# Performance work log

Hardware: AMD Instinct MI355X
Metric: run time of the kernel (lower is better)

## Reference

```python
"""One layer of a hybrid autoregressive decoder trunk (post-norm, DeepNorm residual scaling).

Inputs:
  x   (BATCH, SEQ, D_MODEL) float32  residual-stream input (embedding output)
  mem (BATCH, MEM_LEN, D_MODEL) float32  fixed memory tokens
  plus all learned parameters (per-layer tensors carry a leading DEPTH axis).
Output:
  (BATCH, SEQ, D_MODEL) float32

Per layer:
  1. hybrid mixer: one combined input projection of the (post-normed) stream, partitioned into
     an S5 diagonal state-space branch (32 groups of 16 channels, 64-dim complex state per group,
     ZOH, associative scan, Re(C h) + D u, GLU) and a native-sparse-attention branch
     (compressed / selected top-k gathered / sliding-window, each with its own K/V, ALiBi,
     per-head sigmoid branch gates). Each branch is projected to D_MODEL, merged by per-channel
     sigmoid gates, then one output projection. x <- LN(alpha*x + mixer(x)).
  2. 4-head cross-attention into mem. x <- LN(alpha*x + xattn(x, mem)).
  3. SwiGLU FFN. x <- LN(alpha*x + ffn(x)).
"""
import math
import jax, jax.numpy as jnp
from jax import lax
import numpy as np

D_MODEL = 1024
BATCH = 16
SEQ = 2048
DEPTH = 1

MEM_LEN = 256

SSM_WIDTH = 512
SSM_GROUP = 16
SSM_GROUPS = SSM_WIDTH // SSM_GROUP
SSM_STATE = 64
SSM_DT_MIN = 1e-3
SSM_DT_MAX = 1e-1
SSM_EIG_CLIP = -1e-4

N_HEADS = 16
N_KV_HEADS = 4
HEAD_DIM = 64
GQA_GROUP = N_HEADS // N_KV_HEADS
CMP_BLOCK = 32
CMP_STRIDE = 16
CMP_HIDDEN = 256
SLC_BLOCK = 64
SLC_TOP_N = 8
WINDOW = 512
Q_BLOCK = 64
SEL_BIG = 1e9

X_HEADS = 4
X_HEAD_DIM = D_MODEL // X_HEADS

D_FF = 256 * ((8 * D_MODEL + 3 * 256 - 1) // (3 * 256))

DEEPNORM_ALPHA = (2.0 * DEPTH) ** 0.25
DEEPNORM_BETA = (8.0 * DEPTH) ** -0.25
LN_EPS = 1e-5

Q_WIDTH = N_HEADS * HEAD_DIM
KV_WIDTH = 2 * N_KV_HEADS * HEAD_DIM
IN_SPLITS = (SSM_WIDTH, Q_WIDTH, KV_WIDTH, KV_WIDTH, KV_WIDTH, 3 * N_HEADS, 2 * D_MODEL)
IN_WIDTH = sum(IN_SPLITS)


def _layer_norm(x, g, b):
    xf = x.astype(jnp.float32)
    mu = jnp.mean(xf, axis=-1, keepdims=True)
    var = jnp.mean(jnp.square(xf - mu), axis=-1, keepdims=True)
    return ((xf - mu) * lax.rsqrt(var + LN_EPS) * g + b).astype(x.dtype)


def _masked_softmax(s, mask):
    s = jnp.where(mask, s, -jnp.inf)
    m = jnp.max(s, axis=-1, keepdims=True)
    m = jnp.where(jnp.isfinite(m), m, 0.0)
    p = jnp.exp(s - m)
    return p / jnp.maximum(jnp.sum(p, axis=-1, keepdims=True), 1e-30)


def _alibi_slopes():
    h = jnp.arange(1, N_HEADS + 1, dtype=jnp.float32)
    return jnp.exp2(-8.0 * h / N_HEADS)


def _s5_branch(u, a_re, a_im, b_re, b_im, c_re, c_im, d_skip, log_dt, w_glu, b_glu, w_o):
    bsz, L, _ = u.shape
    uf = u.astype(jnp.float32)
    ug = uf.reshape(bsz, L, SSM_GROUPS, SSM_GROUP)
    lam_re = jnp.minimum(a_re.astype(jnp.float32), SSM_EIG_CLIP)
    lam_im = a_im.astype(jnp.float32)
    dt = jnp.exp(log_dt.astype(jnp.float32))[:, None]
    mag = jnp.exp(lam_re * dt)
    lb_re = mag * jnp.cos(lam_im * dt)
    lb_im = mag * jnp.sin(lam_im * dt)
    den = jnp.square(lam_re) + jnp.square(lam_im)
    nr = lb_re - 1.0
    f_re = (nr * lam_re + lb_im * lam_im) / den
    f_im = (lb_im * lam_re - nr * lam_im) / den
    br = b_re.astype(jnp.float32)
    bi = b_im.astype(jnp.float32)
    bb_re = f_re[..., None] * br - f_im[..., None] * bi
    bb_im = f_re[..., None] * bi + f_im[..., None] * br
    bu_re = jnp.einsum('blgc,gnc->blgn', ug, bb_re)
    bu_im = jnp.einsum('blgc,gnc->blgn', ug, bb_im)
    shape_a = (1, L, SSM_GROUPS, SSM_STATE)
    a_seq_re = jnp.broadcast_to(lb_re[None, None], shape_a)
    a_seq_im = jnp.broadcast_to(lb_im[None, None], shape_a)

    def combine(e1, e2):
        a1r, a1i, b1r, b1i = e1
        a2r, a2i, b2r, b2i = e2
        return (a1r * a2r - a1i * a2i,
                a1r * a2i + a1i * a2r,
                a2r * b1r - a2i * b1i + b2r,
                a2r * b1i + a2i * b1r + b2i)

    _, _, h_re, h_im = lax.associative_scan(combine, (a_seq_re, a_seq_im, bu_re, bu_im), axis=1)
    y = (jnp.einsum('blgn,gcn->blgc', h_re, c_re.astype(jnp.float32))
         - jnp.einsum('blgn,gcn->blgc', h_im, c_im.astype(jnp.float32)))
    y = y.reshape(bsz, L, SSM_WIDTH) + d_skip.astype(jnp.float32) * uf
    g = jax.nn.gelu(y)
    y = g * jax.nn.sigmoid(g @ w_glu.astype(jnp.float32) + b_glu.astype(jnp.float32))
    return y.astype(u.dtype) @ w_o


def _nsa_branch(q, kv_cmp, kv_slc, kv_win, gate_logits, cmp_pos, cmp_w1, cmp_b1, cmp_w2, w_o):
    bsz, L = q.shape[0], q.shape[1]
    n_cmp = L // CMP_STRIDE - CMP_BLOCK // CMP_STRIDE + 1
    n_slc = L // SLC_BLOCK
    n_sel = min(SLC_TOP_N, n_slc)
    scale = HEAD_DIM ** -0.5
    slopes = _alibi_slopes().reshape(N_KV_HEADS, GQA_GROUP)

    kv = jnp.moveaxis(kv_cmp, 2, 0)
    chunks = kv.reshape(2, bsz, L // CMP_STRIDE, CMP_STRIDE, N_KV_HEADS, HEAD_DIM)
    blocks = jnp.concatenate([chunks[:, :, r:r + n_cmp] for r in range(CMP_BLOCK // CMP_STRIDE)], axis=3)
    blocks = blocks + cmp_pos[:, None, None, :, None, :]
    flat = jnp.moveaxis(blocks, 3, 4).reshape(2, bsz, n_cmp, N_KV_HEADS, CMP_BLOCK * HEAD_DIM)
    hid = jax.nn.gelu(jnp.einsum('zbnhf,zfe->zbnhe', flat, cmp_w1) + cmp_b1[:, None, None, None, :])
    comp = jnp.einsum('zbnhe,zed->zbnhd', hid, cmp_w2)
    k_c, v_c = comp[0], comp[1]
    cmp_start = jnp.arange(n_cmp) * CMP_STRIDE
    cmp_end = cmp_start + CMP_BLOCK - 1
    slc_start = jnp.arange(n_slc) * SLC_BLOCK
    overlap = ((cmp_start[:, None] < slc_start[None, :] + SLC_BLOCK)
               & (cmp_end[:, None] >= slc_start[None, :])).astype(jnp.float32)

    k_s = kv_slc[:, :, 0].reshape(bsz, n_slc, SLC_BLOCK, N_KV_HEADS, HEAD_DIM).transpose(0, 3, 1, 2, 4)
    v_s = kv_slc[:, :, 1].reshape(bsz, n_slc, SLC_BLOCK, N_KV_HEADS, HEAD_DIM).transpose(0, 3, 1, 2, 4)

    pad = ((0, 0), (WINDOW, 0), (0, 0), (0, 0))
    k_w = jnp.pad(kv_win[:, :, 0], pad)
    v_w = jnp.pad(kv_win[:, :, 1], pad)

    qg = q.reshape(bsz, L, N_KV_HEADS, GQA_GROUP, HEAD_DIM)
    b_idx = jnp.arange(bsz)[:, None, None, None]
    h_idx = jnp.arange(N_KV_HEADS)[None, :, None, None]
    blk = jnp.arange(n_slc)
    in_blk = jnp.arange(SLC_BLOCK)
    win_off = jnp.arange(WINDOW + Q_BLOCK) - WINDOW

    def query_block(c):
        t0 = c * Q_BLOCK
        t = t0 + jnp.arange(Q_BLOCK)
        qc = lax.dynamic_slice_in_dim(qg, t0, Q_BLOCK, axis=1)

        s = jnp.einsum('bqhgd,bnhd->bhgqn', qc, k_c, preferred_element_type=jnp.float32) * scale
        dist = t[:, None] - cmp_end[None, :]
        s = s - slopes[:, :, None, None] * dist
        p_cmp = _masked_softmax(s, dist >= 0)
        o_cmp = jnp.einsum('bhgqn,bnhd->bqhgd', p_cmp, v_c)

        imp = jnp.einsum('bhgqn,nj->bhqj', p_cmp, overlap)
        cur = t // SLC_BLOCK
        forced = (blk[None, :] == 0) | (blk[None, :] == cur[:, None]) | (blk[None, :] == cur[:, None] - 1)
        future = blk[None, :] * SLC_BLOCK > t[:, None]
        imp = jnp.where(forced, SEL_BIG, jnp.where(future, -SEL_BIG, imp))
        _, idx = lax.top_k(imp, n_sel)
        k_sel = k_s[b_idx, h_idx, idx].reshape(bsz, N_KV_HEADS, Q_BLOCK, n_sel * SLC_BLOCK, HEAD_DIM)
        v_sel = v_s[b_idx, h_idx, idx].reshape(bsz, N_KV_HEADS, Q_BLOCK, n_sel * SLC_BLOCK, HEAD_DIM)
        s_pos = (idx[..., None] * SLC_BLOCK + in_blk).reshape(bsz, N_KV_HEADS, Q_BLOCK, n_sel * SLC_BLOCK)
        dist = t[:, None] - s_pos
        s = jnp.einsum('bqhgd,bhqsd->bhgqs', qc, k_sel, preferred_element_type=jnp.float32) * scale
        s = s - slopes[:, :, None, None] * dist[:, :, None]
        p = _masked_softmax(s, (dist >= 0)[:, :, None])
        o_slc = jnp.einsum('bhgqs,bhqsd->bqhgd', p, v_sel)

        k_wc = lax.dynamic_slice_in_dim(k_w, t0, WINDOW + Q_BLOCK, axis=1)
        v_wc = lax.dynamic_slice_in_dim(v_w, t0, WINDOW + Q_BLOCK, axis=1)
        w_pos = t0 + win_off
        dist = t[:, None] - w_pos[None, :]
        mask = (dist >= 0) & (dist < WINDOW) & (w_pos[None, :] >= 0)
        s = jnp.einsum('bqhgd,bkhd->bhgqk', qc, k_wc, preferred_element_type=jnp.float32) * scale
        s = s - slopes[:, :, None, None] * dist
        p = _masked_softmax(s, mask)
        o_win = jnp.einsum('bhgqk,bkhd->bqhgd', p, v_wc)
        return jnp.stack([o_cmp, o_slc, o_win], axis=0).astype(q.dtype)

    o = lax.map(query_block, jnp.arange(L // Q_BLOCK))
    o = jnp.moveaxis(o, 0, 2).reshape(3, bsz, L, N_HEADS, HEAD_DIM)
    g = jax.nn.sigmoid(gate_logits.astype(jnp.float32)).reshape(bsz, L, N_HEADS, 3)
    o = jnp.einsum('zblhd,blhz->blhd', o, g)
    return o.reshape(bsz, L, Q_WIDTH).astype(q.dtype) @ w_o


def _memory_cross_attention(h, mem, w_q, w_kv, w_o):
    bsz, L, _ = h.shape
    m = mem.shape[1]
    q = (h @ w_q).reshape(bsz, L, X_HEADS, X_HEAD_DIM)
    kv = (mem @ w_kv).reshape(bsz, m, 2, X_HEADS, X_HEAD_DIM)
    s = jnp.einsum('blhd,bmhd->bhlm', q, kv[:, :, 0], preferred_element_type=jnp.float32) * (X_HEAD_DIM ** -0.5)
    p = jax.nn.softmax(s, axis=-1)
    o = jnp.einsum('bhlm,bmhd->blhd', p, kv[:, :, 1]).astype(h.dtype)
    return o.reshape(bsz, L, D_MODEL) @ w_o


def _swiglu(h, w_in, w_out):
    gate, up = jnp.split(h @ w_in, 2, axis=-1)
    return (jax.nn.silu(gate) * up) @ w_out


def setup_inputs(seed: int = 0) -> dict:
    key = jax.random.key(seed)
    keys = iter(jax.random.split(key, 40))

    def nrm(shape, std):
        return std * jax.random.normal(next(keys), shape, jnp.float32)

    G, N = SSM_GROUPS, SSM_STATE
    n_idx = jnp.arange(N, dtype=jnp.float32)
    return {
        "x": nrm((BATCH, SEQ, D_MODEL), 1.0),
        "mem": nrm((BATCH, MEM_LEN, D_MODEL), 1.0),
        "ln_emb_g": 1.0 + nrm((D_MODEL,), 0.02),
        "ln_emb_b": nrm((D_MODEL,), 0.02),
        "w_in": nrm((DEPTH, D_MODEL, IN_WIDTH), D_MODEL ** -0.5),
        "ssm_a_re": -0.5 + nrm((DEPTH, G, N), 0.01),
        "ssm_a_im": jnp.pi * n_idx + nrm((DEPTH, G, N), 0.01),
        "ssm_b_re": nrm((DEPTH, G, N, SSM_GROUP), (2.0 * SSM_GROUP) ** -0.5),
        "ssm_b_im": nrm((DEPTH, G, N, SSM_GROUP), (2.0 * SSM_GROUP) ** -0.5),
        "ssm_c_re": nrm((DEPTH, G, SSM_GROUP, N), (2.0 * N) ** -0.5),
        "ssm_c_im": nrm((DEPTH, G, SSM_GROUP, N), (2.0 * N) ** -0.5),
        "ssm_d": nrm((DEPTH, SSM_WIDTH), 1.0),
        "ssm_log_dt": jax.random.uniform(next(keys), (DEPTH, G), jnp.float32,
                                         minval=math.log(SSM_DT_MIN), maxval=math.log(SSM_DT_MAX)),
        "ssm_w_glu": nrm((DEPTH, SSM_WIDTH, SSM_WIDTH), SSM_WIDTH ** -0.5),
        "ssm_b_glu": nrm((DEPTH, SSM_WIDTH), 0.01),
        "ssm_w_out": nrm((DEPTH, SSM_WIDTH, D_MODEL), SSM_WIDTH ** -0.5),
        "cmp_pos": nrm((DEPTH, 2, CMP_BLOCK, HEAD_DIM), 0.02),
        "cmp_w1": nrm((DEPTH, 2, CMP_BLOCK * HEAD_DIM, CMP_HIDDEN), (CMP_BLOCK * HEAD_DIM) ** -0.5),
        "cmp_b1": nrm((DEPTH, 2, CMP_HIDDEN), 0.01),
        "cmp_w2": nrm((DEPTH, 2, CMP_HIDDEN, HEAD_DIM), CMP_HIDDEN ** -0.5),
        "nsa_w_out": nrm((DEPTH, Q_WIDTH, D_MODEL), Q_WIDTH ** -0.5),
        "w_out": nrm((DEPTH, D_MODEL, D_MODEL), DEEPNORM_BETA * D_MODEL ** -0.5),
        "ln1_g": 1.0 + nrm((DEPTH, D_MODEL), 0.02),
        "ln1_b": nrm((DEPTH, D_MODEL), 0.02),
        "xattn_w_q": nrm((DEPTH, D_MODEL, D_MODEL), D_MODEL ** -0.5),
        "xattn_w_kv": nrm((DEPTH, D_MODEL, 2 * D_MODEL), D_MODEL ** -0.5),
        "xattn_w_o": nrm((DEPTH, D_MODEL, D_MODEL), DEEPNORM_BETA * D_MODEL ** -0.5),
        "ln2_g": 1.0 + nrm((DEPTH, D_MODEL), 0.02),
        "ln2_b": nrm((DEPTH, D_MODEL), 0.02),
        "ffn_w_in": nrm((DEPTH, D_MODEL, 2 * D_FF), D_MODEL ** -0.5),
        "ffn_w_out": nrm((DEPTH, D_FF, D_MODEL), DEEPNORM_BETA * D_FF ** -0.5),
        "ln3_g": 1.0 + nrm((DEPTH, D_MODEL), 0.02),
        "ln3_b": nrm((DEPTH, D_MODEL), 0.02),
    }


def reference(x, mem, ln_emb_g, ln_emb_b, w_in, ssm_a_re, ssm_a_im, ssm_b_re, ssm_b_im,
              ssm_c_re, ssm_c_im, ssm_d, ssm_log_dt, ssm_w_glu, ssm_b_glu, ssm_w_out,
              cmp_pos, cmp_w1, cmp_b1, cmp_w2, nsa_w_out, w_out, ln1_g, ln1_b,
              xattn_w_q, xattn_w_kv, xattn_w_o, ln2_g, ln2_b,
              ffn_w_in, ffn_w_out, ln3_g, ln3_b):
    bsz, L, _ = x.shape
    cuts = np.cumsum(IN_SPLITS)[:-1].tolist()
    h = _layer_norm(x, ln_emb_g, ln_emb_b)
    for l in range(DEPTH):
        z = h @ w_in[l]
        u, q, kv_c, kv_s, kv_w, g_nsa, g_mix = jnp.split(z, cuts, axis=-1)
        y_ssm = _s5_branch(u, ssm_a_re[l], ssm_a_im[l], ssm_b_re[l], ssm_b_im[l],
                           ssm_c_re[l], ssm_c_im[l], ssm_d[l], ssm_log_dt[l],
                           ssm_w_glu[l], ssm_b_glu[l], ssm_w_out[l])
        kv_shape = (bsz, L, 2, N_KV_HEADS, HEAD_DIM)
        y_nsa = _nsa_branch(q.reshape(bsz, L, N_HEADS, HEAD_DIM), kv_c.reshape(kv_shape),
                            kv_s.reshape(kv_shape), kv_w.reshape(kv_shape), g_nsa,
                            cmp_pos[l], cmp_w1[l], cmp_b1[l], cmp_w2[l], nsa_w_out[l])
        gate_ssm, gate_nsa = jnp.split(jax.nn.sigmoid(g_mix), 2, axis=-1)
        mixed = (gate_ssm * y_ssm + gate_nsa * y_nsa) @ w_out[l]
        h = _layer_norm(DEEPNORM_ALPHA * h + mixed, ln1_g[l], ln1_b[l])
        h = _layer_norm(DEEPNORM_ALPHA * h + _memory_cross_attention(h, mem, xattn_w_q[l], xattn_w_kv[l], xattn_w_o[l]),
                        ln2_g[l], ln2_b[l])
        h = _layer_norm(DEEPNORM_ALPHA * h + _swiglu(h, ffn_w_in[l], ffn_w_out[l]), ln3_g[l], ln3_b[l])
    return h
```

## Files before the change

kernel.hip:

```cpp
#include <hip/hip_runtime.h>
#include <hip/hip_cooperative_groups.h>
#include <cstdio>
#include <cstdint>
namespace cg = cooperative_groups;

typedef unsigned short bf16_t;
typedef short bf16x8 __attribute__((ext_vector_type(8)));
typedef float f32x4 __attribute__((ext_vector_type(4)));
typedef unsigned u32x4 __attribute__((ext_vector_type(4)));
typedef unsigned u32x2 __attribute__((ext_vector_type(2)));
#define DEV __device__ __forceinline__

constexpr int T_ = 32768, L_ = 2048;
constexpr float LOG2E = 1.4426950408889634f;
constexpr float ALPHA = 1.189207115002721f;
constexpr float LN_EPS = 1e-5f;
constexpr float NEG = -1e30f;
constexpr int LDS_BYTES = 81920;
constexpr size_t MiB = 1048576;

constexpr size_t O_WIN_T = 0;
constexpr size_t O_WGLU_T = O_WIN_T + 5376ull * 1024 * 2;
constexpr size_t O_WSOUT_T = O_WGLU_T + 512ull * 512 * 2;
constexpr size_t O_W1_T = O_WSOUT_T + 1024ull * 512 * 2;
constexpr size_t O_W2_T = O_W1_T + 2ull * 256 * 2048 * 2;
constexpr size_t O_WNOUT_T = O_W2_T + 2ull * 128 * 256 * 2;
constexpr size_t O_WOUT_T = O_WNOUT_T + 2 * MiB;
constexpr size_t O_WXQ_T = O_WOUT_T + 2 * MiB;
constexpr size_t O_WXKV_T = O_WXQ_T + 2 * MiB;
constexpr size_t O_WXO_T = O_WXKV_T + 4 * MiB;
constexpr size_t O_WFIN_T = O_WXO_T + 2 * MiB;
constexpr size_t O_WFOUT_T = O_WFIN_T + 5632ull * 1024 * 2;
constexpr size_t O_BT1 = O_WFOUT_T + 1024ull * 2816 * 2;
constexpr size_t O_MTW = O_BT1 + 4 * MiB;
constexpr size_t O_KC = O_MTW + 20 * MiB;
constexpr size_t O_VCT = O_KC + 1 * MiB;
constexpr size_t O_GN = O_VCT + 1 * MiB;
constexpr size_t O_ST0 = O_GN + 6 * MiB;
constexpr size_t O_ST1 = O_ST0 + 262144;
constexpr size_t O_ST2 = O_ST1 + 262144;
constexpr size_t O_BIAS2 = O_ST2 + 262144;
constexpr size_t O_BPART = O_BIAS2 + 4096;
constexpr size_t O_BAR = O_BPART + 32768;
constexpr size_t O_A = 76 * MiB;
constexpr size_t O_KVC = O_A;
constexpr size_t O_KS = O_A + 32 * MiB;
constexpr size_t O_VST = O_A + 48 * MiB;
constexpr size_t O_KW = O_A + 64 * MiB;
constexpr size_t O_VWT = O_A + 80 * MiB;
constexpr size_t O_GB = O_A + 96 * MiB;
constexpr size_t O_MIXIN = O_A;
constexpr size_t O_MEMB = O_A + 64 * MiB;
constexpr size_t O_XK = O_A + 72 * MiB;
constexpr size_t O_XVT = O_A + 80 * MiB;
constexpr size_t O_V2 = O_A;
constexpr size_t O_B = O_A + 128 * MiB;
constexpr size_t O_SS = O_B;
constexpr size_t O_HID = O_B + 16 * MiB;
constexpr size_t O_Y = O_B + 64 * MiB;
constexpr size_t O_GM = O_Y;
constexpr size_t O_V1 = O_Y;
constexpr size_t O_X = O_Y + 128 * MiB;
constexpr size_t O_QB = O_X;
constexpr size_t O_UH = O_X + 64 * MiB;
constexpr size_t O_YS = O_X + 64 * MiB;
constexpr size_t O_FB = O_Y;
constexpr size_t WS_NEED = O_X + 104 * MiB;
static_assert(O_BAR + 16384 <= O_A, "F region overflow");

struct P {
    const float* in[33];
    float* out;
    unsigned char* ws;
    int ph_lo, ph_hi, coop, pad;
};

DEV int get_tid() { int t = threadIdx.x; asm volatile("" : "+v"(t)); return t; }
DEV int get_bid() { int t = blockIdx.x; asm volatile("" : "+s"(t)); return t; }
typedef __bf16 bf2_t __attribute__((ext_vector_type(2)));
typedef float f32x2_t __attribute__((ext_vector_type(2)));
DEV unsigned cvt_pk_bf16(float lo, float hi) { const f32x2_t f = {lo, hi}; const bf2_t r = __builtin_convertvector(f, bf2_t); return __builtin_bit_cast(unsigned, r); }
DEV bf16_t f2bf(float v) { return (bf16_t)(cvt_pk_bf16(v, 0.f) & 0xffffu); }
DEV float bf2f(unsigned v) { return __uint_as_float(v << 16); }
DEV float bflo(unsigned w) { return __uint_as_float(w << 16); }
DEV float bfhi(unsigned w) { return __uint_as_float(w & 0xffff0000u); }
DEV float fexp2(float x) { return __builtin_amdgcn_exp2f(x); }
DEV float frcp(float x) { return __builtin_amdgcn_rcpf(x); }
DEV float sigmoidf_(float x) { return frcp(1.f + fexp2(-x * LOG2E)); }
DEV float gelu_tanh(float x) { const float u = 0.7978845608028654f * (x + 0.044715f * x * x * x); return x * frcp(1.f + fexp2(-2.f * LOG2E * u)); }
DEV void st_bf4(bf16_t* p, float a, float b, float c, float d) { u32x2 w; w.x = cvt_pk_bf16(a, b); w.y = cvt_pk_bf16(c, d); *(u32x2*)p = w; }
DEV f32x4 ld_bf4(const bf16_t* p) { const u32x2 w = *(const u32x2*)p; return (f32x4){bflo(w.x), bfhi(w.x), bflo(w.y), bfhi(w.y)}; }
DEV float wred_sum(float v) {
#pragma unroll
    for (int o = 32; o >= 1; o >>= 1) v += __shfl_xor(v, o);
    return v;
}

DEV void ln_pass(const float* src, const float* g, const float* b, bf16_t* dstb, float* stats, float* dstf) {
    const int lane = get_tid() & 63, wid = get_tid() >> 6;
    const int nw = gridDim.x * 4;
    for (int row = get_bid() * 4 + wid; row < T_; row += nw) {
        const f32x4* p = (const f32x4*)(src + (size_t)row * 1024);
        f32x4 v[4];
#pragma unroll
        for (int i = 0; i < 4; ++i) v[i] = p[lane + 64 * i];
        float s = 0.f;
#pragma unroll
        for (int i = 0; i < 4; ++i) s += (v[i][0] + v[i][1]) + (v[i][2] + v[i][3]);
        s = wred_sum(s);
        const float mu = s * (1.f / 1024.f);
        float q = 0.f;
#pragma unroll
        for (int i = 0; i < 4; ++i) { const f32x4 d = v[i] - mu; q += (d[0] * d[0] + d[1] * d[1]) + (d[2] * d[2] + d[3] * d[3]); }
        q = wred_sum(q);
        const float rstd = 1.0f / sqrtf(q * (1.f / 1024.f) + LN_EPS);
        if (stats && lane == 0) { stats[row * 2] = mu; stats[row * 2 + 1] = rstd; }
#pragma unroll
        for (int i = 0; i < 4; ++i) {
            const int col = (lane + 64 * i) * 4;
            const f32x4 gg = *(const f32x4*)(g + col), bb = *(const f32x4*)(b + col);
            const f32x4 y = (v[i] - mu) * rstd * gg + bb;
            if (dstb) st_bf4(dstb + (size_t)row * 1024 + col, y[0], y[1], y[2], y[3]);
            if (dstf) *(f32x4*)(dstf + (size_t)row * 1024 + col) = y;
        }
    }
}

DEV int colmap(int mode, int n) {
    if (mode == 0) return n;
    if (mode == 1) return n < 3072 ? n : (n < 5120 ? n + 48 : (n < 5168 ? n - 5120 + 3072 : -1));
    if (mode == 2) { const int blk = n >> 5, r = n & 31; return r < 16 ? blk * 16 + r : 2816 + blk * 16 + (r - 16); }
    return n < 64 ? n : -1;
}
DEV void conv_job(const float* src, int ldsrc, int K, int N, bf16_t* dst, int mode, unsigned char* lds, int& cursor) {
    const int tid = get_tid(), lane = tid & 63, gw = get_bid() * 4 + (tid >> 6), nw = gridDim.x * 4;
    const int kb = K / 32, nitem = (N / 64) * kb;
    for (int t = (gw + nw - (cursor % nw)) % nw; t < nitem; t += nw) {
        const int k0 = (t % kb) * 32, n = (t / kb) * 64 + lane;
        const int sc = colmap(mode, n);
        float e[32];
#pragma unroll
        for (int r = 0; r < 32; ++r) e[r] = sc >= 0 ? src[(size_t)(k0 + r) * ldsrc + sc] : 0.f;
#pragma unroll
        for (int q = 0; q < 4; ++q) { u32x4 w; w.x = cvt_pk_bf16(e[8 * q], e[8 * q + 1]); w.y = cvt_pk_bf16(e[8 * q + 2], e[8 * q + 3]); w.z = cvt_pk_bf16(e[8 * q + 4], e[8 * q + 5]); w.w = cvt_pk_bf16(e[8 * q + 6], e[8 * q + 7]);
            *(u32x4*)(dst + (size_t)n * K + k0 + 8 * q) = w; }
    }
    cursor += nitem;
}

struct SsmIn { const float *a_re, *a_im, *b_re, *b_im, *c_re, *c_im, *log_dt; };
DEV void lb_pow(const SsmIn& s, int g, int n, float p, float& re, float& im) {
    const float lre = fminf(s.a_re[g * 64 + n], -1e-4f), lim = s.a_im[g * 64 + n], dt = expf(s.log_dt[g]);
    const float mag = expf(lre * dt * p); float sn, cs; sincosf(lim * dt * p, &sn, &cs);
    re = mag * cs; im = mag * sn;
}
DEV void bbar(const SsmIn& s, int g, int n, int c, float& re, float& im) {
    const float lre = fminf(s.a_re[g * 64 + n], -1e-4f), lim = s.a_im[g * 64 + n], dt = expf(s.log_dt[g]);
    const float mag = expf(lre * dt); float sn, cs; sincosf(lim * dt, &sn, &cs);
    const float sh = sinf(0.5f * lim * dt);
    const float nr = expm1f(lre * dt) - mag * 2.f * sh * sh, lbi = mag * sn;
    const float den = lre * lre + lim * lim;
    const float fre = (nr * lre + lbi * lim) / den, fim = (lbi * lre - nr * lim) / den;
    const float br = s.b_re[(g * 64 + n) * 16 + c], bi = s.b_im[(g * 64 + n) * 16 + c];
    re = fre * br - fim * bi; im = fre * bi + fim * br;
}
DEV void ssm_prep(const SsmIn& s, bf16_t* BT1, bf16_t* MTW, unsigned char* lds) {
    const int tid = get_tid();
    float* pw = (float*)lds;
    float* bb = pw + 33 * 128;
    float* cc = bb + 2048;
    float* fn = cc + 2048;
    float* km = fn + 128;
    for (int job = get_bid(); job < 512; job += gridDim.x) {
        const int g = job >> 4, pt = job & 15;
        __syncthreads();
        for (int e = tid; e < 33 * 64; e += 256) { float pr, pi; lb_pow(s, g, e & 63, (float)(e >> 6), pr, pi); pw[e * 2] = pr; pw[e * 2 + 1] = pi; }
        if (tid < 64) {
            const int n = tid;
            const float lre = fminf(s.a_re[g * 64 + n], -1e-4f), lim = s.a_im[g * 64 + n], dt = expf(s.log_dt[g]);
            const float mag = expf(lre * dt); float sn, cs; sincosf(lim * dt, &sn, &cs);
            const float sh = sinf(0.5f * lim * dt);
            const float nr = expm1f(lre * dt) - mag * 2.f * sh * sh, lbi = mag * sn;
            const float den = lre * lre + lim * lim;
            fn[n * 2] = (nr * lre + lbi * lim) / den; fn[n * 2 + 1] = (lbi * lre - nr * lim) / den;
        }
        for (int e = tid; e < 1024; e += 256) { const int c = e >> 6, n = e & 63; cc[e * 2] = s.c_re[(g * 16 + c) * 64 + n]; cc[e * 2 + 1] = s.c_im[(g * 16 + c) * 64 + n]; }
        __syncthreads();
        for (int e = tid; e < 1024; e += 256) { const int n = e >> 4; const float fre = fn[n * 2], fim = fn[n * 2 + 1];
            const float br = s.b_re[(g * 64) * 16 + e], bi = s.b_im[(g * 64) * 16 + e];
            bb[e * 2] = fre * br - fim * bi; bb[e * 2 + 1] = fre * bi + fim * br; }
        __syncthreads();
        for (int i = tid; i < 4096; i += 256) { const int e = pt * 4096 + i, nn = e >> 9, kk = e & 511, n = nn & 63, sidx = kk >> 4, c = kk & 15;
            const float pr = pw[((31 - sidx) * 64 + n) * 2], pi = pw[((31 - sidx) * 64 + n) * 2 + 1], br = bb[(n * 16 + c) * 2], bi = bb[(n * 16 + c) * 2 + 1];
            BT1[(size_t)g * 65536 + e] = f2bf((nn >> 6) ? (pr * bi + pi * br) : (pr * br - pi * bi)); }
        for (int i = tid; i < 4096; i += 256) { const int e = pt * 4096 + i, nn = e & 127, r = e >> 7, n = nn & 63, tau = r >> 4, c = r & 15;
            const float pr = pw[((tau + 1) * 64 + n) * 2], pi = pw[((tau + 1) * 64 + n) * 2 + 1], cr = cc[(c * 64 + n) * 2], ci = cc[(c * 64 + n) * 2 + 1];
            MTW[((size_t)g * 512 + r) * 640 + 512 + nn] = f2bf((nn >> 6) ? -(cr * pi + ci * pr) : (cr * pr - ci * pi)); }
        for (int i = tid; i < 32 * 512; i += 256) { const int r = pt * 32 + (i >> 9), kk = i & 511; if ((kk >> 4) > (r >> 4)) MTW[((size_t)g * 512 + r) * 640 + kk] = 0; }
        for (int dd = 0; dd < 2; ++dd) { const int d = 2 * pt + dd, c = tid >> 4, c2 = tid & 15; float acc = 0.f;
            for (int n = 0; n < 64; ++n) { const float cr = cc[(c * 64 + n) * 2], ci = cc[(c * 64 + n) * 2 + 1], pr = pw[(d * 64 + n) * 2], pi = pw[(d * 64 + n) * 2 + 1];
                const float xr = cr * pr - ci * pi, xi = cr * pi + ci * pr; acc += xr * bb[(n * 16 + c2) * 2] - xi * bb[(n * 16 + c2) * 2 + 1]; }
            km[dd * 256 + tid] = acc; }
        __syncthreads();
        for (int dd = 0; dd < 2; ++dd) { const int d = 2 * pt + dd; const bf16_t v = f2bf(km[dd * 256 + tid]); const int c = tid >> 4, c2 = tid & 15;
            for (int sidx = 0; sidx + d < 32; ++sidx) MTW[((size_t)g * 512 + (sidx + d) * 16 + c) * 640 + sidx * 16 + c2] = v; }
    }
    __syncthreads();
}
DEV void ssm_scan(const SsmIn& s, const float* SS, bf16_t* UH) {
    for (int idx = get_bid() * 256 + get_tid(); idx < 32768; idx += gridDim.x * 256) {
        const int n = idx & 63, b = (idx >> 6) & 15, g = idx >> 10;
        float ar, ai; lb_pow(s, g, n, 32.f, ar, ai);
        float hr = 0.f, hi = 0.f;
        const size_t row0 = (size_t)(g * 16 + b) * 64;
#pragma unroll 8
        for (int k = 0; k < 64; ++k) {
            UH[(row0 + k) * 640 + 512 + n] = f2bf(hr); UH[(row0 + k) * 640 + 576 + n] = f2bf(hi);
            const float sr = SS[(row0 + k) * 128 + n], si = SS[(row0 + k) * 128 + 64 + n];
            const float nr = ar * hr - ai * hi + sr, ni = ar * hi + ai * hr + si;
            hr = nr; hi = ni;
        }
    }
}

struct GemmP { const bf16_t* A; const bf16_t* Bt; int lda, ldb, MT, NT, KT, nbatch; };
#define GLAS __attribute__((address_space(3)))
template <int WM, class Addr, class Epi>
DEV void gemm_run(const GemmP p, const Addr ad, const Epi epi, unsigned char* lds_) {
    constexpr int TM = 32 * WM, ABYTES = TM * 64, STAGE = ABYTES + 8192, NST = (WM == 4) ? 4 : 3, NLA = WM / 2, NL = NLA + 2;
    GLAS unsigned char* lds = (GLAS unsigned char*)lds_;
    const int tid = get_tid(), lane = tid & 63, wid = __builtin_amdgcn_readfirstlane(tid >> 6), wr = wid >> 1, wc = wid & 1, l15 = lane & 15, quad = lane >> 4;
    const int G = gridDim.x;
    const int nx = (G % 8 == 0) ? 8 : 1, x = get_bid() % nx, jx = get_bid() / nx, stride = G / nx;
    const int MTT = p.MT / (WM / 4);
    const int SRtot = (p.nbatch * MTT) / 8, per = 8 * p.NT, KT = p.KT * 2;
    int offA[NLA], offB[2];
#pragma unroll
    for (int i = 0; i < NLA; ++i) { const int slot = (wid + 4 * i) * 64 + lane, row = slot >> 2, c = (slot & 3) ^ ((row >> 2) & 3); offA[i] = row * p.lda + c * 8; }
#pragma unroll
    for (int i = 0; i < 2; ++i) { const int slot = (wid + 4 * i) * 64 + lane, row = slot >> 2, c = (slot & 3) ^ ((row >> 2) & 3); offB[i] = row * p.ldb + c * 8; }
    const int swz = ((quad ^ (l15 >> 2)) & 3) * 16;
    const int aoff = (wr * (WM * 16) + l15) * 64 + swz, boff = ABYTES + (wc * 64 + l15) * 64 + swz;
    int ls = jx, lkt = 0; const bf16_t* lA = nullptr; const bf16_t* lB = nullptr; bool lvalid;
#define GEMM_DECODE_L() do { const int q_ = ls / per, rem_ = ls % per, sr_ = x + nx * q_; lvalid = sr_ < SRtot; if (lvalid) { const int R_ = sr_ * 8 + (rem_ & 7), b_ = R_ / MTT; \
        lA = p.A + ad.a_off(b_) + (size_t)((R_ % MTT) * TM) * p.lda; lB = p.Bt + ad.b_off(b_) + (size_t)((rem_ >> 3) * 128) * p.ldb; } } while (0)
#define GEMM_ISSUE(stg) do { _Pragma("unroll") for (int i_ = 0; i_ < NLA; ++i_) \
        __builtin_amdgcn_global_load_lds((const unsigned*)(lA + offA[i_] + lkt * 32), (GLAS unsigned*)(lds + (stg) * STAGE + (wid + 4 * i_) * 1024), 16, 0, 0); \
        _Pragma("unroll") for (int i_ = 0; i_ < 2; ++i_) \
        __builtin_amdgcn_global_load_lds((const unsigned*)(lB + offB[i_] + lkt * 32), (GLAS unsigned*)(lds + (stg) * STAGE + ABYTES + (wid + 4 * i_) * 1024), 16, 0, 0); \
        ++issued; if (++lkt == KT) { lkt = 0; ls += stride; GEMM_DECODE_L(); } } while (0)
    GEMM_DECODE_L();
    int issued = 0;
    asm volatile("s_waitcnt vmcnt(0)" ::: "memory");
    __syncthreads();
#pragma unroll 1
    for (int t = 0; t < NST - 1; ++t) if (lvalid) GEMM_ISSUE(t);
    f32x4 acc[WM][4];
#pragma unroll
    for (int i = 0; i < WM; ++i)
#pragma unroll
        for (int j = 0; j < 4; ++j) acc[i][j] = (f32x4){0.f, 0.f, 0.f, 0.f};
    int cs = jx, ckt = 0, cst = 0; bool drain = false;
#pragma unroll 1
    for (int it = 0; it < issued; ++it) {
        const int y = issued - it - 1;
        if (drain || y == 0) asm volatile("s_waitcnt vmcnt(0)" ::: "memory");
        else if (WM == 4) { if (y == 1) asm volatile("s_waitcnt vmcnt(4)" ::: "memory"); else asm volatile("s_waitcnt vmcnt(8)" ::: "memory"); }
        else asm volatile("s_waitcnt vmcnt(6)" ::: "memory");
        drain = false;
        __builtin_amdgcn_s_barrier();
        asm volatile("" ::: "memory");
        { const int nst = cst == 0 ? NST - 1 : cst - 1;
          if (lvalid) GEMM_ISSUE(nst); }
        asm volatile("" ::: "memory");
        const GLAS unsigned char* st = lds + cst * STAGE;
        cst = cst + 1 == NST ? 0 : cst + 1;
        bf16x8 af[WM], bfr[4];
#pragma unroll
        for (int i = 0; i < 4; ++i) bfr[i] = *(const GLAS bf16x8*)(st + boff + i * 1024);
#pragma unroll
        for (int i = 0; i < WM; ++i) af[i] = *(const GLAS bf16x8*)(st + aoff + i * 1024);
#pragma unroll
        for (int mi = 0; mi < WM; ++mi)
#pragma unroll
            for (int ni = 0; ni < 4; ++ni) acc[mi][ni] = __builtin_amdgcn_mfma_f32_16x16x32_bf16(bfr[ni], af[mi], acc[mi][ni], 0, 0, 0);
        if (++ckt == KT) {
            const int q_ = cs / per, rem_ = cs % per, R_ = (x + nx * q_) * 8 + (rem_ & 7);
#pragma unroll
            for (int h = 0; h < WM / 4; ++h)
                epi(reinterpret_cast<const f32x4 (&)[4][4]>(acc[4 * h]), R_ / MTT, (R_ % MTT) * TM + wr * (WM * 16) + h * 64, (rem_ >> 3) * 128 + wc * 64, l15, quad);
#pragma unroll
            for (int i = 0; i < WM; ++i)
#pragma unroll
                for (int j = 0; j < 4; ++j) acc[i][j] = (f32x4){0.f, 0.f, 0.f, 0.f};
            ckt = 0; cs += stride; drain = true;
        }
    }
    asm volatile("s_waitcnt vmcnt(0) lgkmcnt(0)" ::: "memory");
    __syncthreads();
#undef GEMM_DECODE_L
#undef GEMM_ISSUE
}
struct AddrNone { DEV size_t a_off(int) const { return 0; } DEV size_t b_off(int) const { return 0; } };
struct AddrStride { size_t as, bs; DEV size_t a_off(int b) const { return as * b; } DEV size_t b_off(int b) const { return bs * b; } };
struct AddrCmp1 { DEV size_t a_off(int b) const { return (size_t)b * 2048 * 64; } DEV size_t b_off(int b) const { return (size_t)((b >> 2) & 1) * 256 * 2048; } };
struct AddrCmp2 { DEV size_t a_off(int b) const { return (size_t)b * 128 * 256; } DEV size_t b_off(int b) const { return (size_t)((b >> 2) & 1) * 128 * 256; } };

#define EPI_ARGS const f32x4 (&acc)[4][4], int batch, int m0, int n0, int l15, int quad
struct EpiIn {
    bf16_t *UH, *Qb, *KVC, *KS, *VST, *KW, *VWT, *GM; float* GN;
    DEV void operator()(EPI_ARGS) const {
#pragma unroll
        for (int mi = 0; mi < 4; ++mi) {
            const int t = m0 + mi * 16 + l15, b = t >> 11, tt = t & 2047;
#pragma unroll
            for (int ni = 0; ni < 4; ++ni) {
                const f32x4 v = acc[mi][ni];
                const int c = n0 + ni * 16 + quad * 4;
                if (n0 < 512) {
                    const int g = c >> 4;
                    st_bf4(UH + ((size_t)((g * 16 + b) * 64 + (tt >> 5))) * 640 + (tt & 31) * 16 + (c & 15), v[0], v[1], v[2], v[3]);
                } else if (n0 < 1536) {
                    const float sc = 0.125f * LOG2E;
                    st_bf4(Qb + (size_t)t * 1024 + (c - 512), v[0] * sc, v[1] * sc, v[2] * sc, v[3] * sc);
                } else if (n0 < 2048) {
                    const int cc = c - 1536, z = cc >> 8, h = (cc >> 6) & 3, d = cc & 63;
                    st_bf4(KVC + ((size_t)(((b * 2 + z) * 4 + h) * 2048 + tt)) * 64 + d, v[0], v[1], v[2], v[3]);
                } else if (n0 < 3072) {
                    const int cc = (c - 2048) & 511, isw = (c - 2048) >> 9, h = (cc >> 6) & 3, d = cc & 63;
                    if (cc < 256) st_bf4((isw ? KW : KS) + ((size_t)((b * 4 + h) * 2048 + tt)) * 64 + d, v[0], v[1], v[2], v[3]);
                    else { bf16_t* o = (isw ? VWT : VST) + ((size_t)((b * 4 + h) * 64 + d)) * 2048 + tt;
#pragma unroll
                        for (int i = 0; i < 4; ++i) o[(size_t)i * 2048] = f2bf(v[i]); }
                } else if (n0 < 5120) {
                    st_bf4(GM + (size_t)t * 2048 + (c - 3072), sigmoidf_(v[0]), sigmoidf_(v[1]), sigmoidf_(v[2]), sigmoidf_(v[3]));
                } else {
                    const int cc = c - 5120;
                    if (cc < 48) *(f32x4*)(GN + (size_t)t * 48 + cc) = (f32x4){sigmoidf_(v[0]), sigmoidf_(v[1]), sigmoidf_(v[2]), sigmoidf_(v[3])};
                }
            }
        }
    }
};
struct EpiXkv {
    bf16_t *XK, *XVT;
    DEV void operator()(EPI_ARGS) const {
#pragma unroll
        for (int mi = 0; mi < 4; ++mi) {
            const int r = m0 + mi * 16 + l15, b = r >> 8, m = r & 255;
#pragma unroll
            for (int ni = 0; ni < 4; ++ni) {
                const f32x4 v = acc[mi][ni]; const int c = n0 + ni * 16 + quad * 4;
                if (n0 < 1024) st_bf4(XK + (size_t)r * 1024 + c, v[0], v[1], v[2], v[3]);
                else { const int cc = c - 1024, h = cc >> 8, d = cc & 255; bf16_t* o = XVT + ((size_t)((b * 4 + h) * 256 + d)) * 256 + m;
#pragma unroll
                    for (int i = 0; i < 4; ++i) o[i * 256] = f2bf(v[i]); }
            }
        }
    }
};
struct EpiSsmA { float* SS;
    DEV void operator()(EPI_ARGS) const {
#pragma unroll
        for (int mi = 0; mi < 4; ++mi)
#pragma unroll
            for (int ni = 0; ni < 4; ++ni) *(f32x4*)(SS + ((size_t)batch * 1024 + m0 + mi * 16 + l15) * 128 + n0 + ni * 16 + quad * 4) = acc[mi][ni];
    }
};
struct EpiCmp1 { bf16_t* HID; const float* bias2;
    DEV void operator()(EPI_ARGS) const {
        const int z = (batch >> 2) & 1;
#pragma unroll
        for (int ni = 0; ni < 4; ++ni) {
            const int c = n0 + ni * 16 + quad * 4; const f32x4 bv = *(const f32x4*)(bias2 + z * 256 + c);
#pragma unroll
            for (int mi = 0; mi < 4; ++mi) { const f32x4 v = acc[mi][ni] + bv;
                st_bf4(HID + ((size_t)batch * 128 + m0 + mi * 16 + l15) * 256 + c, gelu_tanh(v[0]), gelu_tanh(v[1]), gelu_tanh(v[2]), gelu_tanh(v[3])); }
        }
    }
};
struct EpiCmp2 { bf16_t *KC, *VCT;
    DEV void operator()(EPI_ARGS) const {
        if (n0 >= 64) return;
        const int z = (batch >> 2) & 1, bh = (batch >> 3) * 4 + (batch & 3);
#pragma unroll
        for (int mi = 0; mi < 4; ++mi) { const int r = m0 + mi * 16 + l15;
#pragma unroll
            for (int ni = 0; ni < 4; ++ni) { const f32x4 v = acc[mi][ni]; const int c = n0 + ni * 16 + quad * 4;
                if (z == 0) st_bf4(KC + ((size_t)bh * 128 + r) * 64 + c, v[0], v[1], v[2], v[3]);
                else {
#pragma unroll
                    for (int i = 0; i < 4; ++i) VCT[((size_t)bh * 64 + c + i) * 128 + r] = f2bf(v[i]); } } }
    }
};
struct EpiSsmB { const bf16_t* UH; const float* dskip; bf16_t* GB;
    DEV void operator()(EPI_ARGS) const {
#pragma unroll
        for (int mi = 0; mi < 4; ++mi) { const int r = m0 + mi * 16 + l15, b = r >> 6, k = r & 63;
#pragma unroll
            for (int ni = 0; ni < 4; ++ni) { const int col = n0 + ni * 16 + quad * 4, tau = col >> 4, c = col & 15;
                const f32x4 u = ld_bf4(UH + ((size_t)batch * 1024 + r) * 640 + col);
                const f32x4 dv = *(const f32x4*)(dskip + batch * 16 + c);
                const f32x4 y = acc[mi][ni] + dv * u;
                st_bf4(GB + ((size_t)(b * 2048 + k * 32 + tau)) * 512 + batch * 16 + c, gelu_tanh(y[0]), gelu_tanh(y[1]), gelu_tanh(y[2]), gelu_tanh(y[3])); } }
    }
};
struct EpiGlu { const bf16_t* GB; const float* bglu; bf16_t* YS;
    DEV void operator()(EPI_ARGS) const {
#pragma unroll
        for (int ni = 0; ni < 4; ++ni) { const int c = n0 + ni * 16 + quad * 4; const f32x4 bv = *(const f32x4*)(bglu + c);
#pragma unroll
            for (int mi = 0; mi < 4; ++mi) { const size_t o = (size_t)(m0 + mi * 16 + l15) * 512 + c; const f32x4 g = ld_bf4(GB + o); const f32x4 v = acc[mi][ni] + bv;
                st_bf4(YS + o, g[0] * sigmoidf_(v[0]), g[1] * sigmoidf_(v[1]), g[2] * sigmoidf_(v[2]), g[3] * sigmoidf_(v[3])); } }
    }
};
struct EpiSout { const bf16_t* GM; bf16_t* P1;
    DEV void operator()(EPI_ARGS) const {
#pragma unroll
        for (int mi = 0; mi < 4; ++mi) { const size_t t = m0 + mi * 16 + l15;
#pragma unroll
            for (int ni = 0; ni < 4; ++ni) { const int c = n0 + ni * 16 + quad * 4; const f32x4 g = ld_bf4(GM + t * 2048 + c); const f32x4 v = acc[mi][ni] * g;
                st_bf4(P1 + t * 1024 + c, v[0], v[1], v[2], v[3]); } }
    }
};
struct EpiNout { const bf16_t* GM; const bf16_t* P1; bf16_t* MIX;
    DEV void operator()(EPI_ARGS) const {
#pragma unroll
        for (int mi = 0; mi < 4; ++mi) { const size_t t = m0 + mi * 16 + l15;
#pragma unroll
            for (int ni = 0; ni < 4; ++ni) { const int c = n0 + ni * 16 + quad * 4; const f32x4 g = ld_bf4(GM + t * 2048 + 1024 + c); const f32x4 v = acc[mi][ni] * g + ld_bf4(P1 + t * 1024 + c);
                st_bf4(MIX + t * 1024 + c, v[0], v[1], v[2], v[3]); } }
    }
};
struct EpiRes { const float* src; const float* stats; const float* g; const float* b; float* dst;
    DEV void operator()(EPI_ARGS) const {
#pragma unroll
        for (int mi = 0; mi < 4; ++mi) { const size_t t = m0 + mi * 16 + l15; const float mu = stats[t * 2], rs = stats[t * 2 + 1];
#pragma unroll
            for (int ni = 0; ni < 4; ++ni) { const int c = n0 + ni * 16 + quad * 4;
                const f32x4 xv = *(const f32x4*)(src + t * 1024 + c), gg = *(const f32x4*)(g + c), bb = *(const f32x4*)(b + c);
                *(f32x4*)(dst + t * 1024 + c) = ((xv - mu) * rs * gg + bb) * ALPHA + acc[mi][ni]; } }
    }
};
struct EpiScaleBf { bf16_t* O; int ldc; float sc;
    DEV void operator()(EPI_ARGS) const {
#pragma unroll
        for (int mi = 0; mi < 4; ++mi)
#pragma unroll
            for (int ni = 0; ni < 4; ++ni) { const f32x4 v = acc[mi][ni] * sc; st_bf4(O + (size_t)(m0 + mi * 16 + l15) * ldc + n0 + ni * 16 + quad * 4, v[0], v[1], v[2], v[3]); }
    }
};
struct EpiFfnIn { bf16_t* FB;
    DEV void operator()(EPI_ARGS) const {
#pragma unroll
        for (int mi = 0; mi < 4; ++mi) { const size_t t = m0 + mi * 16 + l15;
#pragma unroll
            for (int pp = 0; pp < 2; ++pp) { const f32x4 ga = acc[mi][2 * pp], up = acc[mi][2 * pp + 1]; const int j = (n0 + pp * 32) / 2 + quad * 4;
                st_bf4(FB + t * 2816 + j, ga[0] * sigmoidf_(ga[0]) * up[0], ga[1] * sigmoidf_(ga[1]) * up[1], ga[2] * sigmoidf_(ga[2]) * up[2], ga[3] * sigmoidf_(ga[3]) * up[3]); } }
    }
};

DEV float qmax(float v) { v = fmaxf(v, __shfl_xor(v, 16)); return fmaxf(v, __shfl_xor(v, 32)); }
DEV float qsum(float v) { v += __shfl_xor(v, 16); return v + __shfl_xor(v, 32); }
DEV bf16x8 pack_p(const f32x4& a, const f32x4& b) { u32x4 w; w.x = cvt_pk_bf16(a[0], a[1]); w.y = cvt_pk_bf16(a[2], a[3]); w.z = cvt_pk_bf16(b[0], b[1]); w.w = cvt_pk_bf16(b[2], b[3]); return __builtin_bit_cast(bf16x8, w); }
DEV void st_vt(unsigned char* rowbase, int e, const u32x4& v) {
    const int grp = e >> 2, ep = e & 3, a = ep >> 1, qp = (ep & 1) * 2;
    unsigned char* o = rowbase + grp * 64 + (qp * 8 + a * 4) * 2;
    *(u32x2*)o = (u32x2){v.x, v.y}; *(u32x2*)(o + 16) = (u32x2){v.z, v.w};
}

struct NsaCtx { const bf16_t *Qb, *KC, *VCT, *KS, *VST, *KW, *VWT; const float* GN; bf16_t* ON; };
constexpr float MINIT = -1e20f;

template <int MODE, bool BOUND>
DEV void nsa_tile(const unsigned char* Kl, const unsigned char* Vl, const bf16x8 (&Qf)[2][2], f32x4 (&O)[2][4], float (&m)[2], float (&l)[2],
                  const float (&slope)[2], int dist0, bool sel, int l15, int quad) {
    const float d0f = (float)dist0;
#pragma unroll
    for (int g = 0; g < 2; ++g) {
        f32x4 S[4];
#pragma unroll
        for (int kt = 0; kt < 4; ++kt) { S[kt] = (f32x4){0.f, 0.f, 0.f, 0.f};
#pragma unroll
            for (int ks = 0; ks < 2; ++ks) { const bf16x8 kf = *(const bf16x8*)(Kl + (kt * 16 + l15) * 144 + ks * 64 + quad * 16); S[kt] = __builtin_amdgcn_mfma_f32_16x16x32_bf16(kf, Qf[g][ks], S[kt], 0, 0, 0); } }
        float base = -slope[g] * d0f;
        if (MODE == 0) base = sel ? base : NEG;
        float tmax = NEG;
#pragma unroll
        for (int kt = 0; kt < 4; ++kt)
#pragma unroll
            for (int i = 0; i < 4; ++i) { const int cc = 16 * kt + i;
                float s = fmaf(slope[g], (float)cc, S[kt][i] + base);
                if (BOUND) { bool v = cc <= dist0; if (MODE == 1) v = v && (cc > dist0 - 512); s = v ? s : NEG; }
                S[kt][i] = s; tmax = fmaxf(tmax, s); }
        tmax = qmax(tmax);
        const float mnew = fmaxf(m[g], tmax), alpha = fexp2(m[g] - mnew);
        float rs = 0.f;
#pragma unroll
        for (int kt = 0; kt < 4; ++kt)
#pragma unroll
            for (int i = 0; i < 4; ++i) { const float pv = fexp2(S[kt][i] - mnew); S[kt][i] = pv; rs += pv; }
        rs = qsum(rs);
        l[g] = l[g] * alpha + rs; m[g] = mnew;
        const bf16x8 P0 = pack_p(S[0], S[1]), P1 = pack_p(S[2], S[3]);
#pragma unroll
        for (int dt = 0; dt < 4; ++dt) { O[g][dt] = O[g][dt] * alpha;
            const bf16x8 v0 = *(const bf16x8*)(Vl + (dt * 16 + l15) * 144 + quad * 16), v1 = *(const bf16x8*)(Vl + (dt * 16 + l15) * 144 + 64 + quad * 16);
            O[g][dt] = __builtin_amdgcn_mfma_f32_16x16x32_bf16(v0, P0, O[g][dt], 0, 0, 0);
            O[g][dt] = __builtin_amdgcn_mfma_f32_16x16x32_bf16(v1, P1, O[g][dt], 0, 0, 0); }
    }
}

template <int MODE>
DEV void nsa_tiles(unsigned char* lds, const bf16_t* Kg, const bf16_t* VTg, unsigned tilemask, unsigned wmask, unsigned qmask, int jb0, int jb1,
                   const bf16x8 (&Qf)[2][2], f32x4 (&O)[2][4], float (&m)[2], float (&l)[2], const float (&slope)[2], int tq, int l15, int quad) {
    const int tid = get_tid();
    const int prow = tid >> 3, pe = tid & 7;
    unsigned rem = tilemask;
    int j = __builtin_ctz(rem); rem &= rem - 1;
    u32x4 rk[2], rv[2];
#pragma unroll
    for (int i = 0; i < 2; ++i) { rk[i] = *(const u32x4*)(Kg + (size_t)(64 * j + prow + 32 * i) * 64 + pe * 8); rv[i] = *(const u32x4*)(VTg + (size_t)(prow + 32 * i) * 2048 + 64 * j + pe * 8); }
    int cur = 0;
#pragma unroll
    for (int i = 0; i < 2; ++i) { *(u32x4*)(lds + (prow + 32 * i) * 144 + pe * 16) = rk[i]; st_vt(lds + 9216 + (prow + 32 * i) * 144, pe, rv[i]); }
    __syncthreads();
    for (;;) {
        int jn = -1;
        if (rem) { jn = __builtin_ctz(rem); rem &= rem - 1;
#pragma unroll
            for (int i = 0; i < 2; ++i) { rk[i] = *(const u32x4*)(Kg + (size_t)(64 * jn + prow + 32 * i) * 64 + pe * 8); rv[i] = *(const u32x4*)(VTg + (size_t)(prow + 32 * i) * 2048 + 64 * jn + pe * 8); } }
        const unsigned char* st = lds + cur * 18432;
        if (MODE == 1 || ((wmask >> j) & 1u)) {
            const int dist0 = tq - 64 * j - 4 * quad; const bool sel = (qmask >> j) & 1u;
            if (j == jb0 || j == jb1) nsa_tile<MODE, true>(st, st + 9216, Qf, O, m, l, slope, dist0, sel, l15, quad);
            else nsa_tile<MODE, false>(st, st + 9216, Qf, O, m, l, slope, dist0, sel, l15, quad);
        }
        if (jn >= 0) { unsigned char* sn = lds + (cur ^ 1) * 18432;
#pragma unroll
            for (int i = 0; i < 2; ++i) { *(u32x4*)(sn + (prow + 32 * i) * 144 + pe * 16) = rk[i]; st_vt(sn + 9216 + (prow + 32 * i) * 144, pe, rv[i]); } }
        __syncthreads();
        if (jn < 0) break;
        j = jn; cur ^= 1;
    }
}

DEV void nsa_unit(const NsaCtx& c, int b, int hkv, int qb32, unsigned char* lds) {
    const int tid = get_tid(), lane = tid & 63, wid = tid >> 6, l15 = lane & 15, quad = lane >> 4;
    const int qs = wid & 1, hp = wid >> 1;
    const int tq = qb32 * 32 + qs * 16 + l15, cur = qb32 >> 1;
    const size_t trow = (size_t)b * 2048 + tq;
    const int head0 = hkv * 4 + hp * 2;
    const float* gnp = c.GN + trow * 48 + head0 * 3;
    unsigned char* stash = lds + 36864 + wid * 4096;
    float* xch = (float*)(lds + 53248);
    unsigned* smask = (unsigned*)(lds + 69632);
    const int bh = b * 4 + hkv;
    {
        const bf16_t* Kg = c.KC + (size_t)bh * 128 * 64; const bf16_t* Vg = c.VCT + (size_t)bh * 64 * 128;
#pragma unroll
        for (int i = 0; i < 4; ++i) { const int pc = tid + 256 * i;
            *(u32x4*)(lds + (pc >> 3) * 144 + (pc & 7) * 16) = *(const u32x4*)(Kg + pc * 8);
            st_vt(lds + 18432 + (pc >> 4) * 272, pc & 15, *(const u32x4*)(Vg + pc * 8)); }
    }
    __syncthreads();
    const int nkt = (2 * qb32) / 16 + 1;
    float Mx[8], Sm[8];
#pragma unroll
    for (int kt = 0; kt < 8; ++kt) { Mx[kt] = NEG; Sm[kt] = 0.f; }
#ifdef NSA_NO_CMP
    for (int g = 0; g < 0; ++g) {
#else
#pragma unroll 1
    for (int g = 0; g < 2; ++g) {
#endif
        bf16x8 Qg[2];
#pragma unroll
        for (int ks = 0; ks < 2; ++ks) Qg[ks] = *(const bf16x8*)(c.Qb + trow * 1024 + (head0 + g) * 64 + ks * 32 + quad * 8);
        const float slope_g = exp2f(-0.5f * (float)(head0 + g + 1)) * LOG2E;
        f32x4 S[8];
#pragma unroll
        for (int kt = 0; kt < 8; ++kt) { S[kt] = (f32x4){0.f, 0.f, 0.f, 0.f};
            if (kt < nkt) {
#pragma unroll
                for (int ks = 0; ks < 2; ++ks) { const bf16x8 kf = *(const bf16x8*)(lds + (kt * 16 + l15) * 144 + ks * 64 + quad * 16); S[kt] = __builtin_amdgcn_mfma_f32_16x16x32_bf16(kf, Qg[ks], S[kt], 0, 0, 0); } } }
        float mx = NEG;
        const int d0 = tq - 31 - 64 * quad; const float base = -slope_g * (float)d0;
#pragma unroll
        for (int kt = 0; kt < 8; ++kt)
#pragma unroll
            for (int i = 0; i < 4; ++i) { const int cc = 256 * kt + 16 * i; const float s = (kt < nkt && cc <= d0) ? fmaf(slope_g, (float)cc, S[kt][i] + base) : NEG; S[kt][i] = s; mx = fmaxf(mx, s); }
        mx = qmax(mx);
        float ls = 0.f;
#pragma unroll
        for (int kt = 0; kt < 8; ++kt)
#pragma unroll
            for (int i = 0; i < 4; ++i) ls += S[kt][i] > -1e29f ? fexp2(S[kt][i] - mx) : 0.f;
        ls = qsum(ls);
        const float lcl = fmaxf(ls, 1e-30f), lg = __log2f(lcl) + mx;
        float x3[8];
#pragma unroll
        for (int kt = 0; kt < 8; ++kt) {
#pragma unroll
            for (int i = 0; i < 4; ++i) S[kt][i] = S[kt][i] > -1e29f ? S[kt][i] - lg : NEG;
            x3[kt] = __shfl(S[kt][3], (lane + 48) & 63);
        }
#pragma unroll
        for (int kt = 0; kt < 8; ++kt) {
            const float nb = quad >= 1 ? x3[kt] : (kt >= 1 ? x3[kt >= 1 ? kt - 1 : 0] : NEG);
            const float tm = fmaxf(fmaxf(fmaxf(S[kt][0], S[kt][1]), fmaxf(S[kt][2], S[kt][3])), nb);
            const float nm = fmaxf(Mx[kt], tm);
            Sm[kt] = Sm[kt] * fexp2(Mx[kt] - nm) + fexp2(S[kt][0] - nm) + fexp2(S[kt][1] - nm) + fexp2(S[kt][2] - nm) + fexp2(S[kt][3] - nm) + fexp2(nb - nm);
            Mx[kt] = nm;
        }
        const float gate0 = gnp[g * 3];
        f32x4 Oc[4];
#pragma unroll
        for (int dt = 0; dt < 4; ++dt) Oc[dt] = (f32x4){0.f, 0.f, 0.f, 0.f};
#pragma unroll
        for (int k2 = 0; k2 < 4; ++k2) {
            if (2 * k2 < nkt) {
                f32x4 pa, pb;
#pragma unroll
                for (int i = 0; i < 4; ++i) { pa[i] = fexp2(S[2 * k2][i]); pb[i] = fexp2(S[2 * k2 + 1][i]); }
                const bf16x8 pf = pack_p(pa, pb);
#pragma unroll
                for (int dt = 0; dt < 4; ++dt) { const bf16x8 vf = *(const bf16x8*)(lds + 18432 + (dt * 16 + l15) * 272 + k2 * 64 + quad * 16); Oc[dt] = __builtin_amdgcn_mfma_f32_16x16x32_bf16(vf, pf, Oc[dt], 0, 0, 0); }
            }
        }
#pragma unroll
        for (int dt = 0; dt < 4; ++dt) { const f32x4 v = Oc[dt] * gate0; u32x2 w; w.x = cvt_pk_bf16(v[0], v[1]); w.y = cvt_pk_bf16(v[2], v[3]); *(u32x2*)(stash + ((g * 4 + dt) * 64 + lane) * 8) = w; }
    }
    unsigned qmask;
    if (cur < 8) qmask = (2u << cur) - 1u;
    if (cur >= 8) {
#pragma unroll
        for (int kt = 0; kt < 8; ++kt) { xch[(wid * 16 + kt) * 64 + lane] = Mx[kt]; xch[(wid * 16 + 8 + kt) * 64 + lane] = Sm[kt]; }
    }
    __syncthreads();
    if (cur >= 8) {
        float v[8];
#pragma unroll
        for (int kt = 0; kt < 8; ++kt) {
            const float m2 = xch[((wid ^ 2) * 16 + kt) * 64 + lane], s2 = xch[((wid ^ 2) * 16 + 8 + kt) * 64 + lane];
            const float mm = fmaxf(Mx[kt], m2), ss = Sm[kt] * fexp2(Mx[kt] - mm) + s2 * fexp2(m2 - mm);
            const int jb = 4 * kt + quad; v[kt] = (jb >= 1 && jb <= cur - 2) ? mm + __log2f(ss) : -3e38f; }
        qmask = 1u | (1u << cur) | (1u << (cur - 1));
        for (int r = 0; r < 5; ++r) {
            float bv = v[0]; int bj = quad;
#pragma unroll
            for (int kt = 1; kt < 8; ++kt) if (v[kt] > bv) { bv = v[kt]; bj = 4 * kt + quad; }
#pragma unroll
            for (int o = 16; o <= 32; o <<= 1) { const float ov = __shfl_xor(bv, o); const int oj = __shfl_xor(bj, o); if (ov > bv || (ov == bv && oj < bj)) { bv = ov; bj = oj; } }
            qmask |= 1u << bj;
#pragma unroll
            for (int kt = 0; kt < 8; ++kt) if (4 * kt + quad == bj) v[kt] = -3.2e38f;
        }
    }
    unsigned wmask = qmask;
#pragma unroll
    for (int o = 1; o <= 8; o <<= 1) wmask |= __shfl_xor(wmask, o);
    if (lane == 0) smask[wid] = wmask;
    __syncthreads();
    const unsigned umask = smask[0] | smask[1] | smask[2] | smask[3];
    bf16x8 Qf[2][2]; float slope[2];
#pragma unroll
    for (int g = 0; g < 2; ++g) {
#pragma unroll
        for (int ks = 0; ks < 2; ++ks) Qf[g][ks] = *(const bf16x8*)(c.Qb + trow * 1024 + (head0 + g) * 64 + ks * 32 + quad * 8);
        slope[g] = exp2f(-0.5f * (float)(head0 + g + 1)) * LOG2E;
    }
    f32x4 O[2][4]; float m[2], l[2];
#pragma unroll
    for (int g = 0; g < 2; ++g) { m[g] = MINIT; l[g] = 0.f;
#pragma unroll
        for (int dt = 0; dt < 4; ++dt) O[g][dt] = (f32x4){0.f, 0.f, 0.f, 0.f}; }
#ifndef NSA_NO_SLC
    nsa_tiles<0>(lds, c.KS + (size_t)bh * 2048 * 64, c.VST + (size_t)bh * 64 * 2048, umask, wmask, qmask, cur, cur, Qf, O, m, l, slope, tq, l15, quad);
#endif
#pragma unroll
    for (int g = 0; g < 2; ++g) { const float sc = gnp[g * 3 + 1] / fmaxf(l[g], 1e-30f);
#pragma unroll
        for (int dt = 0; dt < 4; ++dt) { u32x2* sp = (u32x2*)(stash + ((g * 4 + dt) * 64 + lane) * 8); const u32x2 w = *sp;
            const f32x4 v = O[g][dt] * sc + (f32x4){bflo(w.x), bfhi(w.x), bflo(w.y), bfhi(w.y)};
            u32x2 w2; w2.x = cvt_pk_bf16(v[0], v[1]); w2.y = cvt_pk_bf16(v[2], v[3]); *sp = w2;
            O[g][dt] = (f32x4){0.f, 0.f, 0.f, 0.f}; }
        m[g] = MINIT; l[g] = 0.f; }
    const int t0 = qb32 * 32;
    const int jlo = t0 >= 511 ? (t0 - 511) >> 6 : 0;
    const unsigned winmask = ((2u << cur) - 1u) & ~((1u << jlo) - 1u);
#ifndef NSA_NO_WIN
    nsa_tiles<1>(lds, c.KW + (size_t)bh * 2048 * 64, c.VWT + (size_t)bh * 64 * 2048, winmask, 0u, 0u, cur, jlo, Qf, O, m, l, slope, tq, l15, quad);
#endif
#pragma unroll
    for (int g = 0; g < 2; ++g) { const float sc = gnp[g * 3 + 2] / fmaxf(l[g], 1e-30f);
#pragma unroll
        for (int dt = 0; dt < 4; ++dt) { const u32x2 w = *(const u32x2*)(stash + ((g * 4 + dt) * 64 + lane) * 8);
            const f32x4 v = O[g][dt] * sc + (f32x4){bflo(w.x), bfhi(w.x), bflo(w.y), bfhi(w.y)};
            st_bf4(c.ON + trow * 1024 + (head0 + g) * 64 + dt * 16 + quad * 4, v[0], v[1], v[2], v[3]); } }
}

DEV void xattn_unit(const bf16_t* Qx, const bf16_t* XK, const bf16_t* XVT, bf16_t* OX, int b, int h, int qblk, unsigned char* lds) {
    const int tid = get_tid(), lane = tid & 63, wid = tid >> 6, l15 = lane & 15, quad = lane >> 4;
    const size_t trow = (size_t)b * 2048 + qblk * 64 + wid * 16 + l15;
    bf16x8 Qf[8];
#pragma unroll
    for (int ks = 0; ks < 8; ++ks) Qf[ks] = *(const bf16x8*)(Qx + trow * 1024 + h * 256 + ks * 32 + quad * 8);
    f32x4 O[16];
#pragma unroll
    for (int dt = 0; dt < 16; ++dt) O[dt] = (f32x4){0.f, 0.f, 0.f, 0.f};
    float m = NEG, l = 0.f;
    const bf16_t* Kg = XK + (size_t)b * 256 * 1024 + h * 256;
    const bf16_t* Vg = XVT + (size_t)(b * 4 + h) * 256 * 256;
    u32x4 rk[4], rv[4];
#pragma unroll
    for (int i = 0; i < 4; ++i) { const int pc = tid + 256 * i; rk[i] = *(const u32x4*)(Kg + (size_t)(pc >> 5) * 1024 + (pc & 31) * 8); rv[i] = *(const u32x4*)(Vg + (size_t)(pc >> 2) * 256 + (pc & 3) * 8); }
#pragma unroll
    for (int i = 0; i < 4; ++i) { const int pc = tid + 256 * i; *(u32x4*)(lds + (pc >> 5) * 528 + (pc & 31) * 16) = rk[i]; st_vt(lds + 16896 + (pc >> 2) * 80, pc & 3, rv[i]); }
    __syncthreads();
    for (int j = 0; j < 8; ++j) {
        const bool more = j + 1 < 8;
        if (more) {
#pragma unroll
            for (int i = 0; i < 4; ++i) { const int pc = tid + 256 * i; rk[i] = *(const u32x4*)(Kg + (size_t)(32 * (j + 1) + (pc >> 5)) * 1024 + (pc & 31) * 8); rv[i] = *(const u32x4*)(Vg + (size_t)(pc >> 2) * 256 + 32 * (j + 1) + (pc & 3) * 8); } }
        const unsigned char* st = lds + (j & 1) * 37376;
        f32x4 S[2];
#pragma unroll
        for (int kt = 0; kt < 2; ++kt) { S[kt] = (f32x4){0.f, 0.f, 0.f, 0.f};
#pragma unroll
            for (int ks = 0; ks < 8; ++ks) { const bf16x8 kf = *(const bf16x8*)(st + (kt * 16 + l15) * 528 + ks * 64 + quad * 16); S[kt] = __builtin_amdgcn_mfma_f32_16x16x32_bf16(kf, Qf[ks], S[kt], 0, 0, 0); } }
        float tmax = fmaxf(fmaxf(fmaxf(S[0][0], S[0][1]), fmaxf(S[0][2], S[0][3])), fmaxf(fmaxf(S[1][0], S[1][1]), fmaxf(S[1][2], S[1][3])));
        tmax = qmax(tmax);
        const float mnew = fmaxf(m, tmax), alpha = fexp2(m - mnew);
        float rs = 0.f;
#pragma unroll
        for (int kt = 0; kt < 2; ++kt)
#pragma unroll
            for (int i = 0; i < 4; ++i) { const float pv = fexp2(S[kt][i] - mnew); S[kt][i] = pv; rs += pv; }
        rs = qsum(rs); l = l * alpha + rs; m = mnew;
        const bf16x8 pf = pack_p(S[0], S[1]);
#pragma unroll
        for (int dt = 0; dt < 16; ++dt) { O[dt] = O[dt] * alpha; const bf16x8 vf = *(const bf16x8*)(st + 16896 + (dt * 16 + l15) * 80 + quad * 16); O[dt] = __builtin_amdgcn_mfma_f32_16x16x32_bf16(vf, pf, O[dt], 0, 0, 0); }
        if (more) { unsigned char* sn = lds + ((j + 1) & 1) * 37376;
#pragma unroll
            for (int i = 0; i < 4; ++i) { const int pc = tid + 256 * i; *(u32x4*)(sn + (pc >> 5) * 528 + (pc & 31) * 16) = rk[i]; st_vt(sn + 16896 + (pc >> 2) * 80, pc & 3, rv[i]); } }
        __syncthreads();
    }
    const float inv = 1.0f / l;
#pragma unroll
    for (int dt = 0; dt < 16; ++dt) { const f32x4 v = O[dt] * inv; st_bf4(OX + trow * 1024 + h * 256 + dt * 16 + quad * 4, v[0], v[1], v[2], v[3]); }
}


#define XB_TMO      128
#define XB_XCNT(j)  (256  + 64 * (j))
#define XB_XSUB(j)  (1280 + 64 * (j))
#define XB_XGEN(j)  (2304 + 64 * (j))
#define XB_TOP      3328
#define XB_TOPGEN   3392
#define XCD_BAR_WORDS 3456
#define XB_SPIN_CAP (1u << 18)
#define LAS __attribute__((address_space(3)))
DEV unsigned xb_ld(unsigned* p)              { return __hip_atomic_load(p, __ATOMIC_RELAXED, __HIP_MEMORY_SCOPE_AGENT); }
DEV unsigned xb_add(unsigned* p, unsigned v) { return __hip_atomic_fetch_add(p, v, __ATOMIC_RELAXED, __HIP_MEMORY_SCOPE_AGENT); }
DEV unsigned xb_xcc_id() { return (unsigned)__builtin_amdgcn_s_getreg((3 << 11) | 20) & 0xFu; }
#define XB_SPIN(cond, bar) do { unsigned _sp = 0; while (cond) { __builtin_amdgcn_s_sleep(1); \
    if ((++_sp & 255u) == 0u) { if (xb_ld(&(bar)[XB_TMO])) break; if (_sp > XB_SPIN_CAP) { atomicAdd(&(bar)[XB_TMO], 1u); break; } } } } while (0)
struct XcdBarrier { unsigned* bar; unsigned x; volatile LAS unsigned* st; };
DEV XcdBarrier xcd_barrier_post(unsigned* bar, volatile LAS unsigned* st) {
    XcdBarrier b; b.bar = bar; b.x = xb_xcc_id(); b.st = st;
    if (threadIdx.x == 0) (void)xb_add(&bar[XB_XCNT(b.x)], 1u);
    return b;
}
DEV void xcd_barrier_complete(unsigned* bar, unsigned x, unsigned& nloc, unsigned& nx) {
    const unsigned G = gridDim.x * gridDim.y * gridDim.z;
    unsigned sum, cnt, mine, sp = 0u;
    for (;;) {
        sum = 0u; cnt = 0u; mine = 0u;
#pragma unroll
        for (unsigned j = 0; j < 16; ++j) { const unsigned c = xb_ld(&bar[XB_XCNT(j)]); sum += c; cnt += (c > 0u) ? 1u : 0u; mine = (j == x) ? c : mine; }
        if (sum == G) break;
        __builtin_amdgcn_s_sleep(1);
        if ((++sp & 255u) == 0u) { if (xb_ld(&bar[XB_TMO])) break; if (sp > XB_SPIN_CAP) { atomicAdd(&bar[XB_TMO], 1u); break; } }
    }
    nloc = mine > 0u ? mine : 1u; nx = cnt > 0u ? cnt : 1u;
}
DEV void xcd_barrier(const XcdBarrier& b) {
    asm volatile("s_waitcnt vmcnt(0)" ::: "memory");
    __syncthreads();
    if (threadIdx.x == 0) {
        unsigned* bar = b.bar;
        __builtin_amdgcn_s_waitcnt(0);
        unsigned nloc = b.st[0], nx = b.st[1];
        if (nloc == 0u) { xcd_barrier_complete(bar, b.x, nloc, nx); b.st[0] = nloc; b.st[1] = nx; }
        const unsigned old = xb_add(&bar[XB_XSUB(b.x)], 1u);
        const unsigned gen = old / nloc;
        if (old + 1u == (gen + 1u) * nloc) {
            __builtin_amdgcn_fence(__ATOMIC_RELEASE, "agent");
            asm volatile("s_waitcnt vmcnt(0)" ::: "memory");
            const unsigned og = xb_add(&bar[XB_TOP], 1u);
            const unsigned tg = og / nx;
            if (og + 1u == (tg + 1u) * nx) xb_add(&bar[XB_TOPGEN], 1u);
            else XB_SPIN(xb_ld(&bar[XB_TOPGEN]) == tg, bar);
            __builtin_amdgcn_fence(__ATOMIC_ACQUIRE, "agent");
            xb_add(&bar[XB_XGEN(b.x)], 1u);
            asm volatile("s_waitcnt vmcnt(0)" ::: "memory");
        } else {
            XB_SPIN(xb_ld(&bar[XB_XGEN(b.x)]) == gen, bar);
            __builtin_amdgcn_fence(__ATOMIC_ACQUIRE, "agent");
            asm volatile("s_waitcnt vmcnt(0)" ::: "memory");
        }
    }
    __syncthreads();
}

constexpr int NPHASE = 17;
__global__ void __launch_bounds__(256, 2) fwd_kernel(P p) {
    extern __shared__ __attribute__((aligned(16))) unsigned char lds[];
#define WSB(off) ((bf16_t*)(ws + (off)))
#define WSF(off) ((float*)(ws + (off)))
    volatile LAS unsigned* bst = (volatile LAS unsigned*)(LAS unsigned char*)(lds + LDS_BYTES - 16);
    if (threadIdx.x == 0) { bst[0] = 0u; bst[1] = 0u; }
    __syncthreads();
    XcdBarrier gbar; gbar.bar = (unsigned*)(p.ws + O_BAR); gbar.x = 0; gbar.st = bst;
    if (p.coop) gbar = xcd_barrier_post((unsigned*)(p.ws + O_BAR), bst);
    const SsmIn sin_{p.in[5], p.in[6], p.in[7], p.in[8], p.in[9], p.in[10], p.in[12]};
    for (int ph = p.ph_lo; ph < p.ph_hi; ++ph) {
        size_t zoff = 0; asm volatile("" : "+s"(zoff)); unsigned char* ws = p.ws + zoff;
        switch (ph) {
#ifdef ONLY_PHASE
        default: break;
#define CASE(k) case (k): if ((k) != ONLY_PHASE) break; else
#else
#define CASE(k) case (k):
#endif
        CASE(0) {
            const int tid = get_tid();
            ln_pass(p.in[0], p.in[2], p.in[3], WSB(O_B), WSF(O_ST0), nullptr);
            int cur = 0;
            conv_job(p.in[4], 5168, 1024, 5376, WSB(O_WIN_T), 1, lds, cur);
            conv_job(p.in[13], 512, 512, 512, WSB(O_WGLU_T), 0, lds, cur);
            conv_job(p.in[15], 1024, 512, 1024, WSB(O_WSOUT_T), 0, lds, cur);
            conv_job(p.in[17], 256, 2048, 256, WSB(O_W1_T), 0, lds, cur);
            conv_job(p.in[17] + 2048 * 256, 256, 2048, 256, WSB(O_W1_T) + 256 * 2048, 0, lds, cur);
            conv_job(p.in[19], 64, 256, 128, WSB(O_W2_T), 3, lds, cur);
            conv_job(p.in[19] + 256 * 64, 64, 256, 128, WSB(O_W2_T) + 128 * 256, 3, lds, cur);
            conv_job(p.in[20], 1024, 1024, 1024, WSB(O_WNOUT_T), 0, lds, cur);
            conv_job(p.in[21], 1024, 1024, 1024, WSB(O_WOUT_T), 0, lds, cur);
            conv_job(p.in[24], 1024, 1024, 1024, WSB(O_WXQ_T), 0, lds, cur);
            conv_job(p.in[25], 2048, 1024, 2048, WSB(O_WXKV_T), 0, lds, cur);
            conv_job(p.in[26], 1024, 1024, 1024, WSB(O_WXO_T), 0, lds, cur);
            conv_job(p.in[29], 5632, 1024, 5632, WSB(O_WFIN_T), 2, lds, cur);
            conv_job(p.in[30], 1024, 2816, 1024, WSB(O_WFOUT_T), 0, lds, cur);
            for (int it = get_bid(); it < 128; it += gridDim.x) {
                const int z = it >> 6, ec = (it >> 4) & 3, fc = it & 15, e = ec * 64 + (tid & 63), fg = tid >> 6;
                float a = 0.f;
#pragma unroll 8
                for (int f = fc * 128 + fg * 32; f < fc * 128 + fg * 32 + 32; ++f) a += p.in[16][z * 2048 + f] * p.in[17][((size_t)z * 2048 + f) * 256 + e];
                float* red = (float*)lds;
                __syncthreads(); red[tid] = a; __syncthreads();
                if (tid < 64) WSF(O_BPART)[(z * 16 + fc) * 256 + e] = red[tid] + red[tid + 64] + red[tid + 128] + red[tid + 192];
                __syncthreads();
            }
            ssm_prep(sin_, WSB(O_BT1), WSB(O_MTW), lds);
        } break;
        CASE(1) {
            if (get_bid() == 0) { for (int e = get_tid(); e < 512; e += 256) { float a = p.in[18][e]; for (int fc = 0; fc < 16; ++fc) a += WSF(O_BPART)[((e >> 8) * 16 + fc) * 256 + (e & 255)]; WSF(O_BIAS2)[e] = a; } }
            { const GemmP g{WSB(O_B), WSB(O_WIN_T), 1024, 1024, 256, 42, 16, 1};
              const EpiIn e{WSB(O_UH), WSB(O_QB), WSB(O_KVC), WSB(O_KS), WSB(O_VST), WSB(O_KW), WSB(O_VWT), WSB(O_GM), WSF(O_GN)};
              gemm_run<8>(g, AddrNone{}, e, lds); }
        } break;
        CASE(2) {
            { const GemmP g{WSB(O_KVC), WSB(O_W1_T), 1024, 2048, 1, 2, 32, 128};
              const EpiCmp1 e{WSB(O_HID), WSF(O_BIAS2)};
              gemm_run<4>(g, AddrCmp1{}, e, lds); }
            { const GemmP g{WSB(O_UH), WSB(O_BT1), 640, 512, 8, 1, 8, 32};
              const EpiSsmA e{WSF(O_SS)};
              gemm_run<8>(g, AddrStride{1024ull * 640, 128ull * 512}, e, lds); }
        } break;
        CASE(3) {
            ssm_scan(sin_, WSF(O_SS), WSB(O_UH));
            { const GemmP g{WSB(O_HID), WSB(O_W2_T), 256, 256, 1, 1, 4, 128};
              const EpiCmp2 e{WSB(O_KC), WSB(O_VCT)};
              gemm_run<4>(g, AddrCmp2{}, e, lds); }
        } break;
        CASE(4) {
            const NsaCtx c{WSB(O_QB), WSB(O_KC), WSB(O_VCT), WSB(O_KS), WSB(O_VST), WSB(O_KW), WSB(O_VWT), WSF(O_GN), WSB(O_B)};
            const int G = gridDim.x;
            for (int i = 0;; ++i) {
                const int u = (i & 1) ? i * G + (G - 1 - get_bid()) : i * G + get_bid();
                if (i * G >= 4096) break;
                if (u < 4096) { const int qb32 = 63 - (u >> 6), bh = u & 63; nsa_unit(c, bh >> 2, bh & 3, qb32, lds); }
                __syncthreads();
            }
            { const GemmP g{WSB(O_UH), WSB(O_MTW), 640, 640, 8, 4, 10, 32};
              const EpiSsmB e{WSB(O_UH), p.in[11], WSB(O_GB)};
              gemm_run<8>(g, AddrStride{1024ull * 640, 512ull * 640}, e, lds); }
        } break;
        CASE(5) { const GemmP g{WSB(O_GB), WSB(O_WGLU_T), 512, 512, 256, 4, 8, 1}; const EpiGlu e{WSB(O_GB), p.in[14], WSB(O_YS)}; gemm_run<8>(g, AddrNone{}, e, lds); } break;
        CASE(6) { const GemmP g{WSB(O_YS), WSB(O_WSOUT_T), 512, 512, 256, 8, 8, 1}; const EpiSout e{WSB(O_GM), WSB(O_QB)}; gemm_run<8>(g, AddrNone{}, e, lds); } break;
        CASE(7) { const GemmP g{WSB(O_B), WSB(O_WNOUT_T), 1024, 1024, 256, 8, 16, 1}; const EpiNout e{WSB(O_GM), WSB(O_QB), WSB(O_MIXIN)}; gemm_run<8>(g, AddrNone{}, e, lds); } break;
        CASE(8) { const GemmP g{WSB(O_MIXIN), WSB(O_WOUT_T), 1024, 1024, 256, 8, 16, 1}; const EpiRes e{p.in[0], WSF(O_ST0), p.in[2], p.in[3], WSF(O_V1)}; gemm_run<8>(g, AddrNone{}, e, lds); } break;
        CASE(9) { ln_pass(WSF(O_V1), p.in[22], p.in[23], WSB(O_B), WSF(O_ST1), nullptr);
            for (size_t i = (size_t)get_bid() * 256 + get_tid(); i < 4096ull * 1024 / 4; i += (size_t)gridDim.x * 256) { const f32x4 v = ((const f32x4*)p.in[1])[i]; st_bf4(WSB(O_MEMB) + i * 4, v[0], v[1], v[2], v[3]); }
        } break;
        CASE(10) { { const GemmP g{WSB(O_B), WSB(O_WXQ_T), 1024, 1024, 256, 8, 16, 1}; const EpiScaleBf e{WSB(O_QB), 1024, 0.0625f * LOG2E}; gemm_run<8>(g, AddrNone{}, e, lds); }
            { const GemmP g{WSB(O_MEMB), WSB(O_WXKV_T), 1024, 1024, 32, 16, 16, 1};
              const EpiXkv e{WSB(O_XK), WSB(O_XVT)};
              gemm_run<8>(g, AddrNone{}, e, lds); }
        } break;
        CASE(11) {
            for (int u = get_bid(); u < 2048; u += gridDim.x) { const int qblk = u >> 6, bh = u & 63; xattn_unit(WSB(O_QB), WSB(O_XK), WSB(O_XVT), WSB(O_B), bh >> 2, bh & 3, qblk, lds); }
        } break;
        CASE(12) { const GemmP g{WSB(O_B), WSB(O_WXO_T), 1024, 1024, 256, 8, 16, 1}; const EpiRes e{WSF(O_V1), WSF(O_ST1), p.in[22], p.in[23], WSF(O_V2)}; gemm_run<8>(g, AddrNone{}, e, lds); } break;
        CASE(13) ln_pass(WSF(O_V2), p.in[27], p.in[28], WSB(O_B), WSF(O_ST2), nullptr); break;
        CASE(14) { const GemmP g{WSB(O_B), WSB(O_WFIN_T), 1024, 1024, 256, 44, 16, 1}; const EpiFfnIn e{WSB(O_FB)}; gemm_run<8>(g, AddrNone{}, e, lds); } break;
        CASE(15) { const GemmP g{WSB(O_FB), WSB(O_WFOUT_T), 2816, 2816, 256, 8, 44, 1}; const EpiRes e{WSF(O_V2), WSF(O_ST2), p.in[27], p.in[28], WSF(O_V2)}; gemm_run<8>(g, AddrNone{}, e, lds); } break;
        CASE(16) ln_pass(WSF(O_V2), p.in[31], p.in[32], nullptr, nullptr, p.out); break;
        }
        if (ph + 1 < p.ph_hi) { if (p.coop) xcd_barrier(gbar); if (p.pad == 0x5eed) cg::this_grid().sync(); }
    }
}

#ifndef ONE_LAUNCH
#define ONE_LAUNCH 1
#endif
extern "C" void kernel_launch(void* const* d_in, const int* in_sizes, int n_in, void* d_out, int out_size, void* d_ws, size_t ws_size, hipStream_t stream) {
    static int grid = 0;
    if (grid == 0) {
        if (n_in != 33 || out_size != T_ * 1024 || ws_size < WS_NEED) { fprintf(stderr, "kernel_launch: unexpected shapes (n_in %d out %d ws %zu need %zu)\n", n_in, out_size, ws_size, (size_t)WS_NEED); grid = -1; return; }
        int dev = 0, cus = 0, per_cu = 0;
        hipGetDevice(&dev);
        hipDeviceGetAttribute(&cus, hipDeviceAttributeMultiprocessorCount, dev);
        if (hipFuncSetAttribute((const void*)fwd_kernel, hipFuncAttributeMaxDynamicSharedMemorySize, LDS_BYTES) != hipSuccess) { fprintf(stderr, "kernel_launch: hipFuncSetAttribute failed\n"); grid = -1; return; }
        if (hipOccupancyMaxActiveBlocksPerMultiprocessor(&per_cu, (const void*)fwd_kernel, 256, LDS_BYTES) != hipSuccess || per_cu < 1) { fprintf(stderr, "kernel_launch: occupancy query failed (%d)\n", per_cu); per_cu = 1; (void)hipGetLastError(); }
        if (per_cu > 2) per_cu = 2;
        grid = cus * per_cu;
    }
    if (grid < 0) return;
    P p{};
    for (int i = 0; i < 33; ++i) p.in[i] = (const float*)d_in[i];
    p.out = (float*)d_out; p.ws = (unsigned char*)d_ws;
#if ONE_LAUNCH
    p.ph_lo = 0; p.ph_hi = NPHASE; p.coop = 1;
    if (hipMemsetAsync((unsigned char*)d_ws + O_BAR, 0, XCD_BAR_WORDS * 4, stream) != hipSuccess) { fprintf(stderr, "kernel_launch: memset of barrier words failed\n"); return; }
    void* args[] = {&p};
    hipError_t e = hipLaunchCooperativeKernel((const void*)fwd_kernel, dim3(grid), dim3(256), args, LDS_BYTES, stream);
    if (e != hipSuccess) fprintf(stderr, "cooperative launch failed: %s (grid %d)\n", hipGetErrorString(e), grid);
#else
#ifdef STOP_AFTER
    const int nrun = STOP_AFTER + 1;
#else
    const int nrun = NPHASE;
#endif
    for (int ph = 0; ph < nrun; ++ph) {
        p.ph_lo = ph; p.ph_hi = ph + 1; p.coop = 0;
        hipLaunchKernelGGL(fwd_kernel, dim3(grid), dim3(256), LDS_BYTES, stream, p);
    }
#endif
}
```

Before: 2.931 ms.

## Switch persistent kernel to 512-thread blocks with 256-wide GEMM tiles and larger LDS

Raises the block size from 256 to 512 threads (8 waves) with one block per CU. GEMM tiles widen to 256 output columns, the pipeline gets 4 LDS stages, and tile scheduling uses the XCD-local rank instead of a fixed modulo. Attention units get twice the query rows, and the softmax reductions use permlane swaps and packed float2 arithmetic. Several weight layouts (SSM B matrix, compression W2) are zero-padded to fit the wider tiles. The goal is more data reuse per tile and fewer scheduling units, at the cost of lower occupancy and padded wasted work.

Result: faster. 2.865 ms (-2.2%).

```diff
diff --git a/kernel.hip b/kernel.hip
--- a/kernel.hip
+++ b/kernel.hip
@@ -16,7 +16,8 @@
 constexpr float ALPHA = 1.189207115002721f;
 constexpr float LN_EPS = 1e-5f;
 constexpr float NEG = -1e30f;
-constexpr int LDS_BYTES = 81920;
+constexpr int LDS_BYTES = 147456;
+constexpr int NTHR = 512, NWAVE = 8;
 constexpr size_t MiB = 1048576;
 
 constexpr size_t O_WIN_T = 0;
@@ -24,7 +25,7 @@
 constexpr size_t O_WSOUT_T = O_WGLU_T + 512ull * 512 * 2;
 constexpr size_t O_W1_T = O_WSOUT_T + 1024ull * 512 * 2;
 constexpr size_t O_W2_T = O_W1_T + 2ull * 256 * 2048 * 2;
-constexpr size_t O_WNOUT_T = O_W2_T + 2ull * 128 * 256 * 2;
+constexpr size_t O_WNOUT_T = O_W2_T + 2ull * 256 * 256 * 2;
 constexpr size_t O_WOUT_T = O_WNOUT_T + 2 * MiB;
 constexpr size_t O_WXQ_T = O_WOUT_T + 2 * MiB;
 constexpr size_t O_WXKV_T = O_WXQ_T + 2 * MiB;
@@ -32,7 +33,7 @@
 constexpr size_t O_WFIN_T = O_WXO_T + 2 * MiB;
 constexpr size_t O_WFOUT_T = O_WFIN_T + 5632ull * 1024 * 2;
 constexpr size_t O_BT1 = O_WFOUT_T + 1024ull * 2816 * 2;
-constexpr size_t O_MTW = O_BT1 + 4 * MiB;
+constexpr size_t O_MTW = O_BT1 + 8 * MiB;
 constexpr size_t O_KC = O_MTW + 20 * MiB;
 constexpr size_t O_VCT = O_KC + 1 * MiB;
 constexpr size_t O_GN = O_VCT + 1 * MiB;
@@ -42,7 +43,7 @@
 constexpr size_t O_BIAS2 = O_ST2 + 262144;
 constexpr size_t O_BPART = O_BIAS2 + 4096;
 constexpr size_t O_BAR = O_BPART + 32768;
-constexpr size_t O_A = 76 * MiB;
+constexpr size_t O_A = 81 * MiB;
 constexpr size_t O_KVC = O_A;
 constexpr size_t O_KS = O_A + 32 * MiB;
 constexpr size_t O_VST = O_A + 48 * MiB;
@@ -98,8 +99,8 @@
 
 DEV void ln_pass(const float* src, const float* g, const float* b, bf16_t* dstb, float* stats, float* dstf) {
     const int lane = get_tid() & 63, wid = get_tid() >> 6;
-    const int nw = gridDim.x * 4;
-    for (int row = get_bid() * 4 + wid; row < T_; row += nw) {
+    const int nw = gridDim.x * NWAVE;
+    for (int row = get_bid() * NWAVE + wid; row < T_; row += nw) {
         const f32x4* p = (const f32x4*)(src + (size_t)row * 1024);
         f32x4 v[4];
 #pragma unroll
@@ -133,7 +134,7 @@
     return n < 64 ? n : -1;
 }
 DEV void conv_job(const float* src, int ldsrc, int K, int N, bf16_t* dst, int mode, unsigned char* lds, int& cursor) {
-    const int tid = get_tid(), lane = tid & 63, gw = get_bid() * 4 + (tid >> 6), nw = gridDim.x * 4;
+    const int tid = get_tid(), lane = tid & 63, gw = get_bid() * NWAVE + (tid >> 6), nw = gridDim.x * NWAVE;
     const int kb = K / 32, nitem = (N / 64) * kb;
     for (int t = (gw + nw - (cursor % nw)) % nw; t < nitem; t += nw) {
         const int k0 = (t % kb) * 32, n = (t / kb) * 64 + lane;
@@ -174,7 +175,7 @@
     for (int job = get_bid(); job < 512; job += gridDim.x) {
         const int g = job >> 4, pt = job & 15;
         __syncthreads();
-        for (int e = tid; e < 33 * 64; e += 256) { float pr, pi; lb_pow(s, g, e & 63, (float)(e >> 6), pr, pi); pw[e * 2] = pr; pw[e * 2 + 1] = pi; }
+        for (int e = tid; e < 33 * 64; e += NTHR) { float pr, pi; lb_pow(s, g, e & 63, (float)(e >> 6), pr, pi); pw[e * 2] = pr; pw[e * 2 + 1] = pi; }
         if (tid < 64) {
             const int n = tid;
             const float lre = fminf(s.a_re[g * 64 + n], -1e-4f), lim = s.a_im[g * 64 + n], dt = expf(s.log_dt[g]);
@@ -184,31 +185,32 @@
             const float den = lre * lre + lim * lim;
             fn[n * 2] = (nr * lre + lbi * lim) / den; fn[n * 2 + 1] = (lbi * lre - nr * lim) / den;
         }
-        for (int e = tid; e < 1024; e += 256) { const int c = e >> 6, n = e & 63; cc[e * 2] = s.c_re[(g * 16 + c) * 64 + n]; cc[e * 2 + 1] = s.c_im[(g * 16 + c) * 64 + n]; }
+        for (int e = tid; e < 1024; e += NTHR) { const int c = e >> 6, n = e & 63; cc[e * 2] = s.c_re[(g * 16 + c) * 64 + n]; cc[e * 2 + 1] = s.c_im[(g * 16 + c) * 64 + n]; }
         __syncthreads();
-        for (int e = tid; e < 1024; e += 256) { const int n = e >> 4; const float fre = fn[n * 2], fim = fn[n * 2 + 1];
+        for (int e = tid; e < 1024; e += NTHR) { const int n = e >> 4; const float fre = fn[n * 2], fim = fn[n * 2 + 1];
             const float br = s.b_re[(g * 64) * 16 + e], bi = s.b_im[(g * 64) * 16 + e];
             bb[e * 2] = fre * br - fim * bi; bb[e * 2 + 1] = fre * bi + fim * br; }
         __syncthreads();
-        for (int i = tid; i < 4096; i += 256) { const int e = pt * 4096 + i, nn = e >> 9, kk = e & 511, n = nn & 63, sidx = kk >> 4, c = kk & 15;
+        for (int i = tid; i < 4096; i += NTHR) { const int e = pt * 4096 + i, nn = e >> 9, kk = e & 511, n = nn & 63, sidx = kk >> 4, c = kk & 15;
             const float pr = pw[((31 - sidx) * 64 + n) * 2], pi = pw[((31 - sidx) * 64 + n) * 2 + 1], br = bb[(n * 16 + c) * 2], bi = bb[(n * 16 + c) * 2 + 1];
-            BT1[(size_t)g * 65536 + e] = f2bf((nn >> 6) ? (pr * bi + pi * br) : (pr * br - pi * bi)); }
-        for (int i = tid; i < 4096; i += 256) { const int e = pt * 4096 + i, nn = e & 127, r = e >> 7, n = nn & 63, tau = r >> 4, c = r & 15;
+            BT1[(size_t)g * 131072 + e] = f2bf((nn >> 6) ? (pr * bi + pi * br) : (pr * br - pi * bi)); }
+        for (int i = tid; i < 4096; i += NTHR) BT1[(size_t)g * 131072 + 65536 + pt * 4096 + i] = 0;
+        for (int i = tid; i < 4096; i += NTHR) { const int e = pt * 4096 + i, nn = e & 127, r = e >> 7, n = nn & 63, tau = r >> 4, c = r & 15;
             const float pr = pw[((tau + 1) * 64 + n) * 2], pi = pw[((tau + 1) * 64 + n) * 2 + 1], cr = cc[(c * 64 + n) * 2], ci = cc[(c * 64 + n) * 2 + 1];
             MTW[((size_t)g * 512 + r) * 640 + 512 + nn] = f2bf((nn >> 6) ? -(cr * pi + ci * pr) : (cr * pr - ci * pi)); }
-        for (int i = tid; i < 32 * 512; i += 256) { const int r = pt * 32 + (i >> 9), kk = i & 511; if ((kk >> 4) > (r >> 4)) MTW[((size_t)g * 512 + r) * 640 + kk] = 0; }
-        for (int dd = 0; dd < 2; ++dd) { const int d = 2 * pt + dd, c = tid >> 4, c2 = tid & 15; float acc = 0.f;
+        for (int i = tid; i < 32 * 512; i += NTHR) { const int r = pt * 32 + (i >> 9), kk = i & 511; if ((kk >> 4) > (r >> 4)) MTW[((size_t)g * 512 + r) * 640 + kk] = 0; }
+        if (tid < 256) for (int dd = 0; dd < 2; ++dd) { const int d = 2 * pt + dd, c = tid >> 4, c2 = tid & 15; float acc = 0.f;
             for (int n = 0; n < 64; ++n) { const float cr = cc[(c * 64 + n) * 2], ci = cc[(c * 64 + n) * 2 + 1], pr = pw[(d * 64 + n) * 2], pi = pw[(d * 64 + n) * 2 + 1];
                 const float xr = cr * pr - ci * pi, xi = cr * pi + ci * pr; acc += xr * bb[(n * 16 + c2) * 2] - xi * bb[(n * 16 + c2) * 2 + 1]; }
             km[dd * 256 + tid] = acc; }
         __syncthreads();
-        for (int dd = 0; dd < 2; ++dd) { const int d = 2 * pt + dd; const bf16_t v = f2bf(km[dd * 256 + tid]); const int c = tid >> 4, c2 = tid & 15;
+        if (tid < 256) for (int dd = 0; dd < 2; ++dd) { const int d = 2 * pt + dd; const bf16_t v = f2bf(km[dd * 256 + tid]); const int c = tid >> 4, c2 = tid & 15;
             for (int sidx = 0; sidx + d < 32; ++sidx) MTW[((size_t)g * 512 + (sidx + d) * 16 + c) * 640 + sidx * 16 + c2] = v; }
     }
     __syncthreads();
 }
 DEV void ssm_scan(const SsmIn& s, const float* SS, bf16_t* UH) {
-    for (int idx = get_bid() * 256 + get_tid(); idx < 32768; idx += gridDim.x * 256) {
+    for (int idx = get_bid() * NTHR + get_tid(); idx < 32768; idx += gridDim.x * NTHR) {
         const int n = idx & 63, b = (idx >> 6) & 15, g = idx >> 10;
         float ar, ai; lb_pow(s, g, n, 32.f, ar, ai);
         float hr = 0.f, hi = 0.f;
@@ -227,27 +229,31 @@
 #define GLAS __attribute__((address_space(3)))
 template <int WM, class Addr, class Epi>
 DEV void gemm_run(const GemmP p, const Addr ad, const Epi epi, unsigned char* lds_) {
-    constexpr int TM = 32 * WM, ABYTES = TM * 64, STAGE = ABYTES + 8192, NST = (WM == 4) ? 4 : 3, NLA = WM / 2, NL = NLA + 2;
+    constexpr int TM = 32 * WM, ABYTES = TM * 64, STAGE = ABYTES + 16384, NST = 4, NLA = WM / 4, NL = NLA + 2;
     GLAS unsigned char* lds = (GLAS unsigned char*)lds_;
-    const int tid = get_tid(), lane = tid & 63, wid = __builtin_amdgcn_readfirstlane(tid >> 6), wr = wid >> 1, wc = wid & 1, l15 = lane & 15, quad = lane >> 4;
-    const int G = gridDim.x;
-    const int nx = (G % 8 == 0) ? 8 : 1, x = get_bid() % nx, jx = get_bid() / nx, stride = G / nx;
-    const int MTT = p.MT / (WM / 4);
-    const int SRtot = (p.nbatch * MTT) / 8, per = 8 * p.NT, KT = p.KT * 2;
+    const int tid = get_tid(), lane = tid & 63, wid = __builtin_amdgcn_readfirstlane(tid >> 6), wr = wid >> 2, wc = wid & 3, l15 = lane & 15, quad = lane >> 4;
+    int nx, x, jx, stride;
+    { volatile GLAS unsigned* cw = (volatile GLAS unsigned*)(lds + LDS_BYTES - 16);
+      const int nloc = (int)cw[0], nxc = (int)cw[1], rank = (int)cw[2], xcc = (int)cw[3];
+      if (nloc > 0 && xcc < nxc && rank < nloc) { nx = nxc; x = xcc; jx = rank; stride = nloc; }
+      else { nx = 1; x = 0; jx = get_bid(); stride = gridDim.x; } }
+    nx = __builtin_amdgcn_readfirstlane(nx); x = __builtin_amdgcn_readfirstlane(x); jx = __builtin_amdgcn_readfirstlane(jx); stride = __builtin_amdgcn_readfirstlane(stride);
+    const int MTT = p.MT / (WM / 4), NTT = p.NT / 2;
+    const int SRtot = (p.nbatch * MTT) / 8, per = 8 * NTT, KT = p.KT * 2;
     int offA[NLA], offB[2];
 #pragma unroll
-    for (int i = 0; i < NLA; ++i) { const int slot = (wid + 4 * i) * 64 + lane, row = slot >> 2, c = (slot & 3) ^ ((row >> 2) & 3); offA[i] = row * p.lda + c * 8; }
-#pragma unroll
-    for (int i = 0; i < 2; ++i) { const int slot = (wid + 4 * i) * 64 + lane, row = slot >> 2, c = (slot & 3) ^ ((row >> 2) & 3); offB[i] = row * p.ldb + c * 8; }
+    for (int i = 0; i < NLA; ++i) { const int slot = (wid + 8 * i) * 64 + lane, row = slot >> 2, c = (slot & 3) ^ ((row >> 2) & 3); offA[i] = row * p.lda + c * 8; }
+#pragma unroll
+    for (int i = 0; i < 2; ++i) { const int slot = (wid + 8 * i) * 64 + lane, row = slot >> 2, c = (slot & 3) ^ ((row >> 2) & 3); offB[i] = row * p.ldb + c * 8; }
     const int swz = ((quad ^ (l15 >> 2)) & 3) * 16;
     const int aoff = (wr * (WM * 16) + l15) * 64 + swz, boff = ABYTES + (wc * 64 + l15) * 64 + swz;
     int ls = jx, lkt = 0; const bf16_t* lA = nullptr; const bf16_t* lB = nullptr; bool lvalid;
 #define GEMM_DECODE_L() do { const int q_ = ls / per, rem_ = ls % per, sr_ = x + nx * q_; lvalid = sr_ < SRtot; if (lvalid) { const int R_ = sr_ * 8 + (rem_ & 7), b_ = R_ / MTT; \
-        lA = p.A + ad.a_off(b_) + (size_t)((R_ % MTT) * TM) * p.lda; lB = p.Bt + ad.b_off(b_) + (size_t)((rem_ >> 3) * 128) * p.ldb; } } while (0)
+        lA = p.A + ad.a_off(b_) + (size_t)((R_ % MTT) * TM) * p.lda; lB = p.Bt + ad.b_off(b_) + (size_t)((rem_ >> 3) * 256) * p.ldb; } } while (0)
 #define GEMM_ISSUE(stg) do { _Pragma("unroll") for (int i_ = 0; i_ < NLA; ++i_) \
-        __builtin_amdgcn_global_load_lds((const unsigned*)(lA + offA[i_] + lkt * 32), (GLAS unsigned*)(lds + (stg) * STAGE + (wid + 4 * i_) * 1024), 16, 0, 0); \
+        __builtin_amdgcn_global_load_lds((const unsigned*)(lA + offA[i_] + lkt * 32), (GLAS unsigned*)(lds + (stg) * STAGE + (wid + 8 * i_) * 1024), 16, 0, 0); \
         _Pragma("unroll") for (int i_ = 0; i_ < 2; ++i_) \
-        __builtin_amdgcn_global_load_lds((const unsigned*)(lB + offB[i_] + lkt * 32), (GLAS unsigned*)(lds + (stg) * STAGE + ABYTES + (wid + 4 * i_) * 1024), 16, 0, 0); \
+        __builtin_amdgcn_global_load_lds((const unsigned*)(lB + offB[i_] + lkt * 32), (GLAS unsigned*)(lds + (stg) * STAGE + ABYTES + (wid + 8 * i_) * 1024), 16, 0, 0); \
         ++issued; if (++lkt == KT) { lkt = 0; ls += stride; GEMM_DECODE_L(); } } while (0)
     GEMM_DECODE_L();
     int issued = 0;
@@ -265,8 +271,8 @@
     for (int it = 0; it < issued; ++it) {
         const int y = issued - it - 1;
         if (drain || y == 0) asm volatile("s_waitcnt vmcnt(0)" ::: "memory");
-        else if (WM == 4) { if (y == 1) asm volatile("s_waitcnt vmcnt(4)" ::: "memory"); else asm volatile("s_waitcnt vmcnt(8)" ::: "memory"); }
-        else asm volatile("s_waitcnt vmcnt(6)" ::: "memory");
+        else if (WM == 8) { if (y == 1) asm volatile("s_waitcnt vmcnt(4)" ::: "memory"); else asm volatile("s_waitcnt vmcnt(8)" ::: "memory"); }
+        else { if (y == 1) asm volatile("s_waitcnt vmcnt(3)" ::: "memory"); else asm volatile("s_waitcnt vmcnt(6)" ::: "memory"); }
         drain = false;
         __builtin_amdgcn_s_barrier();
         asm volatile("" ::: "memory");
@@ -288,7 +294,7 @@
             const int q_ = cs / per, rem_ = cs % per, R_ = (x + nx * q_) * 8 + (rem_ & 7);
 #pragma unroll
             for (int h = 0; h < WM / 4; ++h)
-                epi(reinterpret_cast<const f32x4 (&)[4][4]>(acc[4 * h]), R_ / MTT, (R_ % MTT) * TM + wr * (WM * 16) + h * 64, (rem_ >> 3) * 128 + wc * 64, l15, quad);
+                epi(reinterpret_cast<const f32x4 (&)[4][4]>(acc[4 * h]), R_ / MTT, (R_ % MTT) * TM + wr * (WM * 16) + h * 64, (rem_ >> 3) * 256 + wc * 64, l15, quad);
 #pragma unroll
             for (int i = 0; i < WM; ++i)
 #pragma unroll
@@ -304,7 +310,7 @@
 struct AddrNone { DEV size_t a_off(int) const { return 0; } DEV size_t b_off(int) const { return 0; } };
 struct AddrStride { size_t as, bs; DEV size_t a_off(int b) const { return as * b; } DEV size_t b_off(int b) const { return bs * b; } };
 struct AddrCmp1 { DEV size_t a_off(int b) const { return (size_t)b * 2048 * 64; } DEV size_t b_off(int b) const { return (size_t)((b >> 2) & 1) * 256 * 2048; } };
-struct AddrCmp2 { DEV size_t a_off(int b) const { return (size_t)b * 128 * 256; } DEV size_t b_off(int b) const { return (size_t)((b >> 2) & 1) * 128 * 256; } };
+struct AddrCmp2 { DEV size_t a_off(int b) const { return (size_t)b * 128 * 256; } DEV size_t b_off(int b) const { return (size_t)((b >> 2) & 1) * 256 * 256; } };
 
 #define EPI_ARGS const f32x4 (&acc)[4][4], int batch, int m0, int n0, int l15, int quad
 struct EpiIn {
@@ -361,6 +367,7 @@
 };
 struct EpiSsmA { float* SS;
     DEV void operator()(EPI_ARGS) const {
+        if (n0 >= 128) return;
 #pragma unroll
         for (int mi = 0; mi < 4; ++mi)
 #pragma unroll
@@ -460,8 +467,10 @@
     }
 };
 
-DEV float qmax(float v) { v = fmaxf(v, __shfl_xor(v, 16)); return fmaxf(v, __shfl_xor(v, 32)); }
-DEV float qsum(float v) { v += __shfl_xor(v, 16); return v + __shfl_xor(v, 32); }
+DEV float qmax(float v) { auto a = __builtin_amdgcn_permlane16_swap(__float_as_uint(v), __float_as_uint(v), false, false); v = fmaxf(__uint_as_float(a[0]), __uint_as_float(a[1]));
+    auto b = __builtin_amdgcn_permlane32_swap(__float_as_uint(v), __float_as_uint(v), false, false); return fmaxf(__uint_as_float(b[0]), __uint_as_float(b[1])); }
+DEV float qsum(float v) { auto a = __builtin_amdgcn_permlane16_swap(__float_as_uint(v), __float_as_uint(v), false, false); v = __uint_as_float(a[0]) + __uint_as_float(a[1]);
+    auto b = __builtin_amdgcn_permlane32_swap(__float_as_uint(v), __float_as_uint(v), false, false); return __uint_as_float(b[0]) + __uint_as_float(b[1]); }
 DEV bf16x8 pack_p(const f32x4& a, const f32x4& b) { u32x4 w; w.x = cvt_pk_bf16(a[0], a[1]); w.y = cvt_pk_bf16(a[2], a[3]); w.z = cvt_pk_bf16(b[0], b[1]); w.w = cvt_pk_bf16(b[2], b[3]); return __builtin_bit_cast(bf16x8, w); }
 DEV void st_vt(unsigned char* rowbase, int e, const u32x4& v) {
     const int grp = e >> 2, ep = e & 3, a = ep >> 1, qp = (ep & 1) * 2;
@@ -485,23 +494,33 @@
             for (int ks = 0; ks < 2; ++ks) { const bf16x8 kf = *(const bf16x8*)(Kl + (kt * 16 + l15) * 144 + ks * 64 + quad * 16); S[kt] = __builtin_amdgcn_mfma_f32_16x16x32_bf16(kf, Qf[g][ks], S[kt], 0, 0, 0); } }
         float base = -slope[g] * d0f;
         if (MODE == 0) base = sel ? base : NEG;
+        typedef float f2 __attribute__((ext_vector_type(2)));
+        const f2 sl_lo = {0.f, slope[g]}, sl_hi = {2.f * slope[g], 3.f * slope[g]};
         float tmax = NEG;
-#pragma unroll
-        for (int kt = 0; kt < 4; ++kt)
-#pragma unroll
-            for (int i = 0; i < 4; ++i) { const int cc = 16 * kt + i;
-                float s = fmaf(slope[g], (float)cc, S[kt][i] + base);
-                if (BOUND) { bool v = cc <= dist0; if (MODE == 1) v = v && (cc > dist0 - 512); s = v ? s : NEG; }
-                S[kt][i] = s; tmax = fmaxf(tmax, s); }
+        f2 Slo[4], Shi[4];
+#pragma unroll
+        for (int kt = 0; kt < 4; ++kt) {
+            const float bk = fmaf(slope[g], (float)(16 * kt), base);
+            f2 lo = (f2){S[kt][0], S[kt][1]} + (sl_lo + bk), hi = (f2){S[kt][2], S[kt][3]} + (sl_hi + bk);
+            if (BOUND) {
+#pragma unroll
+                for (int i = 0; i < 4; ++i) { const int cc = 16 * kt + i; bool v = cc <= dist0; if (MODE == 1) v = v && (cc > dist0 - 512);
+                    if (i < 2) lo[i] = v ? lo[i] : NEG; else hi[i - 2] = v ? hi[i - 2] : NEG; }
+            }
+            Slo[kt] = lo; Shi[kt] = hi;
+            tmax = fmaxf(fmaxf(tmax, lo[0]), lo[1]); tmax = fmaxf(fmaxf(tmax, hi[0]), hi[1]);
+        }
         tmax = qmax(tmax);
         const float mnew = fmaxf(m[g], tmax), alpha = fexp2(m[g] - mnew);
-        float rs = 0.f;
-#pragma unroll
-        for (int kt = 0; kt < 4; ++kt)
-#pragma unroll
-            for (int i = 0; i < 4; ++i) { const float pv = fexp2(S[kt][i] - mnew); S[kt][i] = pv; rs += pv; }
-        rs = qsum(rs);
-        l[g] = l[g] * alpha + rs; m[g] = mnew;
+        f2 rs2 = {0.f, 0.f};
+#pragma unroll
+        for (int kt = 0; kt < 4; ++kt) {
+            const f2 a = Slo[kt] - mnew, b = Shi[kt] - mnew;
+            const f2 pa = {fexp2(a[0]), fexp2(a[1])}, pb = {fexp2(b[0]), fexp2(b[1])};
+            rs2 += pa; rs2 += pb;
+            S[kt] = (f32x4){pa[0], pa[1], pb[0], pb[1]};
+        }
+        l[g] = l[g] * alpha + (rs2[0] + rs2[1]); m[g] = mnew;
         const bf16x8 P0 = pack_p(S[0], S[1]), P1 = pack_p(S[2], S[3]);
 #pragma unroll
         for (int dt = 0; dt < 4; ++dt) { O[g][dt] = O[g][dt] * alpha;
@@ -518,53 +537,49 @@
     const int prow = tid >> 3, pe = tid & 7;
     unsigned rem = tilemask;
     int j = __builtin_ctz(rem); rem &= rem - 1;
-    u32x4 rk[2], rv[2];
-#pragma unroll
-    for (int i = 0; i < 2; ++i) { rk[i] = *(const u32x4*)(Kg + (size_t)(64 * j + prow + 32 * i) * 64 + pe * 8); rv[i] = *(const u32x4*)(VTg + (size_t)(prow + 32 * i) * 2048 + 64 * j + pe * 8); }
+    u32x4 rk, rv;
+    rk = *(const u32x4*)(Kg + (size_t)(64 * j + prow) * 64 + pe * 8); rv = *(const u32x4*)(VTg + (size_t)prow * 2048 + 64 * j + pe * 8);
     int cur = 0;
-#pragma unroll
-    for (int i = 0; i < 2; ++i) { *(u32x4*)(lds + (prow + 32 * i) * 144 + pe * 16) = rk[i]; st_vt(lds + 9216 + (prow + 32 * i) * 144, pe, rv[i]); }
+    *(u32x4*)(lds + prow * 144 + pe * 16) = rk; st_vt(lds + 9216 + prow * 144, pe, rv);
     __syncthreads();
     for (;;) {
         int jn = -1;
         if (rem) { jn = __builtin_ctz(rem); rem &= rem - 1;
-#pragma unroll
-            for (int i = 0; i < 2; ++i) { rk[i] = *(const u32x4*)(Kg + (size_t)(64 * jn + prow + 32 * i) * 64 + pe * 8); rv[i] = *(const u32x4*)(VTg + (size_t)(prow + 32 * i) * 2048 + 64 * jn + pe * 8); } }
+            rk = *(const u32x4*)(Kg + (size_t)(64 * jn + prow) * 64 + pe * 8); rv = *(const u32x4*)(VTg + (size_t)prow * 2048 + 64 * jn + pe * 8); }
+        __builtin_amdgcn_sched_barrier(0);
         const unsigned char* st = lds + cur * 18432;
         if (MODE == 1 || ((wmask >> j) & 1u)) {
             const int dist0 = tq - 64 * j - 4 * quad; const bool sel = (qmask >> j) & 1u;
             if (j == jb0 || j == jb1) nsa_tile<MODE, true>(st, st + 9216, Qf, O, m, l, slope, dist0, sel, l15, quad);
             else nsa_tile<MODE, false>(st, st + 9216, Qf, O, m, l, slope, dist0, sel, l15, quad);
         }
-        if (jn >= 0) { unsigned char* sn = lds + (cur ^ 1) * 18432;
-#pragma unroll
-            for (int i = 0; i < 2; ++i) { *(u32x4*)(sn + (prow + 32 * i) * 144 + pe * 16) = rk[i]; st_vt(sn + 9216 + (prow + 32 * i) * 144, pe, rv[i]); } }
+        if (jn >= 0) { unsigned char* sn = lds + (cur ^ 1) * 18432; *(u32x4*)(sn + prow * 144 + pe * 16) = rk; st_vt(sn + 9216 + prow * 144, pe, rv); }
         __syncthreads();
         if (jn < 0) break;
         j = jn; cur ^= 1;
     }
 }
 
-DEV void nsa_unit(const NsaCtx& c, int b, int hkv, int qb32, unsigned char* lds) {
+DEV void nsa_unit(const NsaCtx& c, int b, int hkv, int qb, unsigned char* lds) {
     const int tid = get_tid(), lane = tid & 63, wid = tid >> 6, l15 = lane & 15, quad = lane >> 4;
-    const int qs = wid & 1, hp = wid >> 1;
-    const int tq = qb32 * 32 + qs * 16 + l15, cur = qb32 >> 1;
+    const int qs = wid & 3, hp = wid >> 2;
+    const int tq = qb * 64 + qs * 16 + l15, cur = qb;
     const size_t trow = (size_t)b * 2048 + tq;
     const int head0 = hkv * 4 + hp * 2;
     const float* gnp = c.GN + trow * 48 + head0 * 3;
     unsigned char* stash = lds + 36864 + wid * 4096;
-    float* xch = (float*)(lds + 53248);
-    unsigned* smask = (unsigned*)(lds + 69632);
+    float* xch = (float*)(lds + 69632);
+    unsigned* smask = (unsigned*)(lds + 102400);
     const int bh = b * 4 + hkv;
     {
         const bf16_t* Kg = c.KC + (size_t)bh * 128 * 64; const bf16_t* Vg = c.VCT + (size_t)bh * 64 * 128;
 #pragma unroll
-        for (int i = 0; i < 4; ++i) { const int pc = tid + 256 * i;
+        for (int i = 0; i < 2; ++i) { const int pc = tid + 512 * i;
             *(u32x4*)(lds + (pc >> 3) * 144 + (pc & 7) * 16) = *(const u32x4*)(Kg + pc * 8);
             st_vt(lds + 18432 + (pc >> 4) * 272, pc & 15, *(const u32x4*)(Vg + pc * 8)); }
     }
     __syncthreads();
-    const int nkt = (2 * qb32) / 16 + 1;
+    const int nkt = (4 * qb + 2) / 16 + 1;
     float Mx[8], Sm[8];
 #pragma unroll
     for (int kt = 0; kt < 8; ++kt) { Mx[kt] = NEG; Sm[kt] = 0.f; }
@@ -642,7 +657,7 @@
         float v[8];
 #pragma unroll
         for (int kt = 0; kt < 8; ++kt) {
-            const float m2 = xch[((wid ^ 2) * 16 + kt) * 64 + lane], s2 = xch[((wid ^ 2) * 16 + 8 + kt) * 64 + lane];
+            const float m2 = xch[((wid ^ 4) * 16 + kt) * 64 + lane], s2 = xch[((wid ^ 4) * 16 + 8 + kt) * 64 + lane];
             const float mm = fmaxf(Mx[kt], m2), ss = Sm[kt] * fexp2(Mx[kt] - mm) + s2 * fexp2(m2 - mm);
             const int jb = 4 * kt + quad; v[kt] = (jb >= 1 && jb <= cur - 2) ? mm + __log2f(ss) : -3e38f; }
         qmask = 1u | (1u << cur) | (1u << (cur - 1));
@@ -662,7 +677,7 @@
     for (int o = 1; o <= 8; o <<= 1) wmask |= __shfl_xor(wmask, o);
     if (lane == 0) smask[wid] = wmask;
     __syncthreads();
-    const unsigned umask = smask[0] | smask[1] | smask[2] | smask[3];
+    const unsigned umask = (smask[0] | smask[1] | smask[2] | smask[3]) | (smask[4] | smask[5] | smask[6] | smask[7]);
     bf16x8 Qf[2][2]; float slope[2];
 #pragma unroll
     for (int g = 0; g < 2; ++g) {
@@ -679,30 +694,29 @@
     nsa_tiles<0>(lds, c.KS + (size_t)bh * 2048 * 64, c.VST + (size_t)bh * 64 * 2048, umask, wmask, qmask, cur, cur, Qf, O, m, l, slope, tq, l15, quad);
 #endif
 #pragma unroll
-    for (int g = 0; g < 2; ++g) { const float sc = gnp[g * 3 + 1] / fmaxf(l[g], 1e-30f);
+    for (int g = 0; g < 2; ++g) { const float sc = gnp[g * 3 + 1] / fmaxf(qsum(l[g]), 1e-30f);
 #pragma unroll
         for (int dt = 0; dt < 4; ++dt) { u32x2* sp = (u32x2*)(stash + ((g * 4 + dt) * 64 + lane) * 8); const u32x2 w = *sp;
             const f32x4 v = O[g][dt] * sc + (f32x4){bflo(w.x), bfhi(w.x), bflo(w.y), bfhi(w.y)};
             u32x2 w2; w2.x = cvt_pk_bf16(v[0], v[1]); w2.y = cvt_pk_bf16(v[2], v[3]); *sp = w2;
             O[g][dt] = (f32x4){0.f, 0.f, 0.f, 0.f}; }
         m[g] = MINIT; l[g] = 0.f; }
-    const int t0 = qb32 * 32;
-    const int jlo = t0 >= 511 ? (t0 - 511) >> 6 : 0;
+    const int jlo = qb >= 8 ? qb - 8 : 0;
     const unsigned winmask = ((2u << cur) - 1u) & ~((1u << jlo) - 1u);
 #ifndef NSA_NO_WIN
     nsa_tiles<1>(lds, c.KW + (size_t)bh * 2048 * 64, c.VWT + (size_t)bh * 64 * 2048, winmask, 0u, 0u, cur, jlo, Qf, O, m, l, slope, tq, l15, quad);
 #endif
 #pragma unroll
-    for (int g = 0; g < 2; ++g) { const float sc = gnp[g * 3 + 2] / fmaxf(l[g], 1e-30f);
+    for (int g = 0; g < 2; ++g) { const float sc = gnp[g * 3 + 2] / fmaxf(qsum(l[g]), 1e-30f);
 #pragma unroll
         for (int dt = 0; dt < 4; ++dt) { const u32x2 w = *(const u32x2*)(stash + ((g * 4 + dt) * 64 + lane) * 8);
             const f32x4 v = O[g][dt] * sc + (f32x4){bflo(w.x), bfhi(w.x), bflo(w.y), bfhi(w.y)};
             st_bf4(c.ON + trow * 1024 + (head0 + g) * 64 + dt * 16 + quad * 4, v[0], v[1], v[2], v[3]); } }
 }
 
-DEV void xattn_unit(const bf16_t* Qx, const bf16_t* XK, const bf16_t* XVT, bf16_t* OX, int b, int h, int qblk, unsigned char* lds) {
+DEV void xattn_unit(const bf16_t* Qx, const bf16_t* XK, const bf16_t* XVT, bf16_t* OX, int b, int h, int qblk  , unsigned char* lds) {
     const int tid = get_tid(), lane = tid & 63, wid = tid >> 6, l15 = lane & 15, quad = lane >> 4;
-    const size_t trow = (size_t)b * 2048 + qblk * 64 + wid * 16 + l15;
+    const size_t trow = (size_t)b * 2048 + qblk * 128 + wid * 16 + l15;
     bf16x8 Qf[8];
 #pragma unroll
     for (int ks = 0; ks < 8; ++ks) Qf[ks] = *(const bf16x8*)(Qx + trow * 1024 + h * 256 + ks * 32 + quad * 8);
@@ -712,17 +726,18 @@
     float m = NEG, l = 0.f;
     const bf16_t* Kg = XK + (size_t)b * 256 * 1024 + h * 256;
     const bf16_t* Vg = XVT + (size_t)(b * 4 + h) * 256 * 256;
-    u32x4 rk[4], rv[4];
-#pragma unroll
-    for (int i = 0; i < 4; ++i) { const int pc = tid + 256 * i; rk[i] = *(const u32x4*)(Kg + (size_t)(pc >> 5) * 1024 + (pc & 31) * 8); rv[i] = *(const u32x4*)(Vg + (size_t)(pc >> 2) * 256 + (pc & 3) * 8); }
-#pragma unroll
-    for (int i = 0; i < 4; ++i) { const int pc = tid + 256 * i; *(u32x4*)(lds + (pc >> 5) * 528 + (pc & 31) * 16) = rk[i]; st_vt(lds + 16896 + (pc >> 2) * 80, pc & 3, rv[i]); }
+    u32x4 rk[2], rv[2];
+#pragma unroll
+    for (int i = 0; i < 2; ++i) { const int pc = tid + 512 * i; rk[i] = *(const u32x4*)(Kg + (size_t)(pc >> 5) * 1024 + (pc & 31) * 8); rv[i] = *(const u32x4*)(Vg + (size_t)(pc >> 2) * 256 + (pc & 3) * 8); }
+#pragma unroll
+    for (int i = 0; i < 2; ++i) { const int pc = tid + 512 * i; *(u32x4*)(lds + (pc >> 5) * 528 + (pc & 31) * 16) = rk[i]; st_vt(lds + 16896 + (pc >> 2) * 80, pc & 3, rv[i]); }
     __syncthreads();
     for (int j = 0; j < 8; ++j) {
         const bool more = j + 1 < 8;
         if (more) {
 #pragma unroll
-            for (int i = 0; i < 4; ++i) { const int pc = tid + 256 * i; rk[i] = *(const u32x4*)(Kg + (size_t)(32 * (j + 1) + (pc >> 5)) * 1024 + (pc & 31) * 8); rv[i] = *(const u32x4*)(Vg + (size_t)(pc >> 2) * 256 + 32 * (j + 1) + (pc & 3) * 8); } }
+            for (int i = 0; i < 2; ++i) { const int pc = tid + 512 * i; rk[i] = *(const u32x4*)(Kg + (size_t)(32 * (j + 1) + (pc >> 5)) * 1024 + (pc & 31) * 8); rv[i] = *(const u32x4*)(Vg + (size_t)(pc >> 2) * 256 + 32 * (j + 1) + (pc & 3) * 8); } }
+        __builtin_amdgcn_sched_barrier(0);
         const unsigned char* st = lds + (j & 1) * 37376;
         f32x4 S[2];
 #pragma unroll
@@ -737,16 +752,16 @@
         for (int kt = 0; kt < 2; ++kt)
 #pragma unroll
             for (int i = 0; i < 4; ++i) { const float pv = fexp2(S[kt][i] - mnew); S[kt][i] = pv; rs += pv; }
-        rs = qsum(rs); l = l * alpha + rs; m = mnew;
+        l = l * alpha + rs; m = mnew;
         const bf16x8 pf = pack_p(S[0], S[1]);
 #pragma unroll
         for (int dt = 0; dt < 16; ++dt) { O[dt] = O[dt] * alpha; const bf16x8 vf = *(const bf16x8*)(st + 16896 + (dt * 16 + l15) * 80 + quad * 16); O[dt] = __builtin_amdgcn_mfma_f32_16x16x32_bf16(vf, pf, O[dt], 0, 0, 0); }
         if (more) { unsigned char* sn = lds + ((j + 1) & 1) * 37376;
 #pragma unroll
-            for (int i = 0; i < 4; ++i) { const int pc = tid + 256 * i; *(u32x4*)(sn + (pc >> 5) * 528 + (pc & 31) * 16) = rk[i]; st_vt(sn + 16896 + (pc >> 2) * 80, pc & 3, rv[i]); } }
+            for (int i = 0; i < 2; ++i) { const int pc = tid + 512 * i; *(u32x4*)(sn + (pc >> 5) * 528 + (pc & 31) * 16) = rk[i]; st_vt(sn + 16896 + (pc >> 2) * 80, pc & 3, rv[i]); } }
         __syncthreads();
     }
-    const float inv = 1.0f / l;
+    const float inv = 1.0f / qsum(l);
 #pragma unroll
     for (int dt = 0; dt < 16; ++dt) { const f32x4 v = O[dt] * inv; st_bf4(OX + trow * 1024 + h * 256 + dt * 16 + quad * 4, v[0], v[1], v[2], v[3]); }
 }
@@ -769,7 +784,7 @@
 struct XcdBarrier { unsigned* bar; unsigned x; volatile LAS unsigned* st; };
 DEV XcdBarrier xcd_barrier_post(unsigned* bar, volatile LAS unsigned* st) {
     XcdBarrier b; b.bar = bar; b.x = xb_xcc_id(); b.st = st;
-    if (threadIdx.x == 0) (void)xb_add(&bar[XB_XCNT(b.x)], 1u);
+    if (threadIdx.x == 0) { st[2] = xb_add(&bar[XB_XCNT(b.x)], 1u); st[3] = b.x; }
     return b;
 }
 DEV void xcd_barrier_complete(unsigned* bar, unsigned x, unsigned& nloc, unsigned& nx) {
@@ -815,12 +830,12 @@
 }
 
 constexpr int NPHASE = 17;
-__global__ void __launch_bounds__(256, 2) fwd_kernel(P p) {
+__global__ void __launch_bounds__(512, 2) fwd_kernel(P p) {
     extern __shared__ __attribute__((aligned(16))) unsigned char lds[];
 #define WSB(off) ((bf16_t*)(ws + (off)))
 #define WSF(off) ((float*)(ws + (off)))
     volatile LAS unsigned* bst = (volatile LAS unsigned*)(LAS unsigned char*)(lds + LDS_BYTES - 16);
-    if (threadIdx.x == 0) { bst[0] = 0u; bst[1] = 0u; }
+    if (threadIdx.x == 0) { bst[0] = 0u; bst[1] = 0u; bst[2] = 0u; bst[3] = 0u; }
     __syncthreads();
     XcdBarrier gbar; gbar.bar = (unsigned*)(p.ws + O_BAR); gbar.x = 0; gbar.st = bst;
     if (p.coop) gbar = xcd_barrier_post((unsigned*)(p.ws + O_BAR), bst);
@@ -843,8 +858,8 @@
             conv_job(p.in[15], 1024, 512, 1024, WSB(O_WSOUT_T), 0, lds, cur);
             conv_job(p.in[17], 256, 2048, 256, WSB(O_W1_T), 0, lds, cur);
             conv_job(p.in[17] + 2048 * 256, 256, 2048, 256, WSB(O_W1_T) + 256 * 2048, 0, lds, cur);
-            conv_job(p.in[19], 64, 256, 128, WSB(O_W2_T), 3, lds, cur);
-            conv_job(p.in[19] + 256 * 64, 64, 256, 128, WSB(O_W2_T) + 128 * 256, 3, lds, cur);
+            conv_job(p.in[19], 64, 256, 256, WSB(O_W2_T), 3, lds, cur);
+            conv_job(p.in[19] + 256 * 64, 64, 256, 256, WSB(O_W2_T) + 256 * 256, 3, lds, cur);
             conv_job(p.in[20], 1024, 1024, 1024, WSB(O_WNOUT_T), 0, lds, cur);
             conv_job(p.in[21], 1024, 1024, 1024, WSB(O_WOUT_T), 0, lds, cur);
             conv_job(p.in[24], 1024, 1024, 1024, WSB(O_WXQ_T), 0, lds, cur);
@@ -856,16 +871,16 @@
                 const int z = it >> 6, ec = (it >> 4) & 3, fc = it & 15, e = ec * 64 + (tid & 63), fg = tid >> 6;
                 float a = 0.f;
 #pragma unroll 8
-                for (int f = fc * 128 + fg * 32; f < fc * 128 + fg * 32 + 32; ++f) a += p.in[16][z * 2048 + f] * p.in[17][((size_t)z * 2048 + f) * 256 + e];
+                for (int f = fc * 128 + fg * 16; f < fc * 128 + fg * 16 + 16; ++f) a += p.in[16][z * 2048 + f] * p.in[17][((size_t)z * 2048 + f) * 256 + e];
                 float* red = (float*)lds;
                 __syncthreads(); red[tid] = a; __syncthreads();
-                if (tid < 64) WSF(O_BPART)[(z * 16 + fc) * 256 + e] = red[tid] + red[tid + 64] + red[tid + 128] + red[tid + 192];
+                if (tid < 64) { float t = 0.f; for (int k = 0; k < 8; ++k) t += red[tid + 64 * k]; WSF(O_BPART)[(z * 16 + fc) * 256 + e] = t; }
                 __syncthreads();
             }
             ssm_prep(sin_, WSB(O_BT1), WSB(O_MTW), lds);
         } break;
         CASE(1) {
-            if (get_bid() == 0) { for (int e = get_tid(); e < 512; e += 256) { float a = p.in[18][e]; for (int fc = 0; fc < 16; ++fc) a += WSF(O_BPART)[((e >> 8) * 16 + fc) * 256 + (e & 255)]; WSF(O_BIAS2)[e] = a; } }
+            if (get_bid() == 0) { for (int e = get_tid(); e < 512; e += NTHR) { float a = p.in[18][e]; for (int fc = 0; fc < 16; ++fc) a += WSF(O_BPART)[((e >> 8) * 16 + fc) * 256 + (e & 255)]; WSF(O_BIAS2)[e] = a; } }
             { const GemmP g{WSB(O_B), WSB(O_WIN_T), 1024, 1024, 256, 42, 16, 1};
               const EpiIn e{WSB(O_UH), WSB(O_QB), WSB(O_KVC), WSB(O_KS), WSB(O_VST), WSB(O_KW), WSB(O_VWT), WSB(O_GM), WSF(O_GN)};
               gemm_run<8>(g, AddrNone{}, e, lds); }
@@ -874,13 +889,13 @@
             { const GemmP g{WSB(O_KVC), WSB(O_W1_T), 1024, 2048, 1, 2, 32, 128};
               const EpiCmp1 e{WSB(O_HID), WSF(O_BIAS2)};
               gemm_run<4>(g, AddrCmp1{}, e, lds); }
-            { const GemmP g{WSB(O_UH), WSB(O_BT1), 640, 512, 8, 1, 8, 32};
+            { const GemmP g{WSB(O_UH), WSB(O_BT1), 640, 512, 8, 2, 8, 32};
               const EpiSsmA e{WSF(O_SS)};
-              gemm_run<8>(g, AddrStride{1024ull * 640, 128ull * 512}, e, lds); }
+              gemm_run<8>(g, AddrStride{1024ull * 640, 256ull * 512}, e, lds); }
         } break;
         CASE(3) {
             ssm_scan(sin_, WSF(O_SS), WSB(O_UH));
-            { const GemmP g{WSB(O_HID), WSB(O_W2_T), 256, 256, 1, 1, 4, 128};
+            { const GemmP g{WSB(O_HID), WSB(O_W2_T), 256, 256, 1, 2, 4, 128};
               const EpiCmp2 e{WSB(O_KC), WSB(O_VCT)};
               gemm_run<4>(g, AddrCmp2{}, e, lds); }
         } break;
@@ -889,8 +904,8 @@
             const int G = gridDim.x;
             for (int i = 0;; ++i) {
                 const int u = (i & 1) ? i * G + (G - 1 - get_bid()) : i * G + get_bid();
-                if (i * G >= 4096) break;
-                if (u < 4096) { const int qb32 = 63 - (u >> 6), bh = u & 63; nsa_unit(c, bh >> 2, bh & 3, qb32, lds); }
+                if (i * G >= 2048) break;
+                if (u < 2048) { const int qb = 31 - (u >> 6), bh = u & 63; nsa_unit(c, bh >> 2, bh & 3, qb, lds); }
                 __syncthreads();
             }
             { const GemmP g{WSB(O_UH), WSB(O_MTW), 640, 640, 8, 4, 10, 32};
@@ -902,7 +917,7 @@
         CASE(7) { const GemmP g{WSB(O_B), WSB(O_WNOUT_T), 1024, 1024, 256, 8, 16, 1}; const EpiNout e{WSB(O_GM), WSB(O_QB), WSB(O_MIXIN)}; gemm_run<8>(g, AddrNone{}, e, lds); } break;
         CASE(8) { const GemmP g{WSB(O_MIXIN), WSB(O_WOUT_T), 1024, 1024, 256, 8, 16, 1}; const EpiRes e{p.in[0], WSF(O_ST0), p.in[2], p.in[3], WSF(O_V1)}; gemm_run<8>(g, AddrNone{}, e, lds); } break;
         CASE(9) { ln_pass(WSF(O_V1), p.in[22], p.in[23], WSB(O_B), WSF(O_ST1), nullptr);
-            for (size_t i = (size_t)get_bid() * 256 + get_tid(); i < 4096ull * 1024 / 4; i += (size_t)gridDim.x * 256) { const f32x4 v = ((const f32x4*)p.in[1])[i]; st_bf4(WSB(O_MEMB) + i * 4, v[0], v[1], v[2], v[3]); }
+            for (size_t i = (size_t)get_bid() * NTHR + get_tid(); i < 4096ull * 1024 / 4; i += (size_t)gridDim.x * NTHR) { const f32x4 v = ((const f32x4*)p.in[1])[i]; st_bf4(WSB(O_MEMB) + i * 4, v[0], v[1], v[2], v[3]); }
         } break;
         CASE(10) { { const GemmP g{WSB(O_B), WSB(O_WXQ_T), 1024, 1024, 256, 8, 16, 1}; const EpiScaleBf e{WSB(O_QB), 1024, 0.0625f * LOG2E}; gemm_run<8>(g, AddrNone{}, e, lds); }
             { const GemmP g{WSB(O_MEMB), WSB(O_WXKV_T), 1024, 1024, 32, 16, 16, 1};
@@ -910,7 +925,7 @@
               gemm_run<8>(g, AddrNone{}, e, lds); }
         } break;
         CASE(11) {
-            for (int u = get_bid(); u < 2048; u += gridDim.x) { const int qblk = u >> 6, bh = u & 63; xattn_unit(WSB(O_QB), WSB(O_XK), WSB(O_XVT), WSB(O_B), bh >> 2, bh & 3, qblk, lds); }
+            for (int u = get_bid(); u < 1024; u += gridDim.x) { const int qblk = u >> 6, bh = u & 63; xattn_unit(WSB(O_QB), WSB(O_XK), WSB(O_XVT), WSB(O_B), bh >> 2, bh & 3, qblk, lds); }
         } break;
         CASE(12) { const GemmP g{WSB(O_B), WSB(O_WXO_T), 1024, 1024, 256, 8, 16, 1}; const EpiRes e{WSF(O_V1), WSF(O_ST1), p.in[22], p.in[23], WSF(O_V2)}; gemm_run<8>(g, AddrNone{}, e, lds); } break;
         CASE(13) ln_pass(WSF(O_V2), p.in[27], p.in[28], WSB(O_B), WSF(O_ST2), nullptr); break;
@@ -933,8 +948,8 @@
         hipGetDevice(&dev);
         hipDeviceGetAttribute(&cus, hipDeviceAttributeMultiprocessorCount, dev);
         if (hipFuncSetAttribute((const void*)fwd_kernel, hipFuncAttributeMaxDynamicSharedMemorySize, LDS_BYTES) != hipSuccess) { fprintf(stderr, "kernel_launch: hipFuncSetAttribute failed\n"); grid = -1; return; }
-        if (hipOccupancyMaxActiveBlocksPerMultiprocessor(&per_cu, (const void*)fwd_kernel, 256, LDS_BYTES) != hipSuccess || per_cu < 1) { fprintf(stderr, "kernel_launch: occupancy query failed (%d)\n", per_cu); per_cu = 1; (void)hipGetLastError(); }
-        if (per_cu > 2) per_cu = 2;
+        if (hipOccupancyMaxActiveBlocksPerMultiprocessor(&per_cu, (const void*)fwd_kernel, NTHR, LDS_BYTES) != hipSuccess || per_cu < 1) { fprintf(stderr, "kernel_launch: occupancy query failed (%d)\n", per_cu); per_cu = 1; (void)hipGetLastError(); }
+        if (per_cu > 1) per_cu = 1;
         grid = cus * per_cu;
     }
     if (grid < 0) return;
@@ -945,7 +960,7 @@
     p.ph_lo = 0; p.ph_hi = NPHASE; p.coop = 1;
     if (hipMemsetAsync((unsigned char*)d_ws + O_BAR, 0, XCD_BAR_WORDS * 4, stream) != hipSuccess) { fprintf(stderr, "kernel_launch: memset of barrier words failed\n"); return; }
     void* args[] = {&p};
-    hipError_t e = hipLaunchCooperativeKernel((const void*)fwd_kernel, dim3(grid), dim3(256), args, LDS_BYTES, stream);
+    hipError_t e = hipLaunchCooperativeKernel((const void*)fwd_kernel, dim3(grid), dim3(NTHR), args, LDS_BYTES, stream);
     if (e != hipSuccess) fprintf(stderr, "cooperative launch failed: %s (grid %d)\n", hipGetErrorString(e), grid);
 #else
 #ifdef STOP_AFTER
@@ -955,7 +970,7 @@
 #endif
     for (int ph = 0; ph < nrun; ++ph) {
         p.ph_lo = ph; p.ph_hi = ph + 1; p.coop = 0;
-        hipLaunchKernelGGL(fwd_kernel, dim3(grid), dim3(256), LDS_BYTES, stream, p);
+        hipLaunchKernelGGL(fwd_kernel, dim3(grid), dim3(NTHR), LDS_BYTES, stream, p);
     }
 #endif
 }
```
